# Kernel optimization log

Measured on AMD Instinct MI355X. Metric: run time of the kernel, lower is better.

Reference implementation:

```python
"""One inference step of a hybrid diffusion / flow-matching backbone (DEPTH = 2 layers).

Trunk (shared by both request groups, same parameter arrays):
  layer 0 (even): adaLN-modulated RMSNorm -> ONE combined input projection feeding two parallel
                  head groups: [A] grouped-query attention (8 q heads / 2 kv heads, hd 128, per-head
                  RMS-normalised q/k, 2-D axial rotary on latent tokens, 128-query blocks) and
                  [B] bidirectional HGRN2 (8 heads, state 128x128, lower-bounded forget gates, chunkwise)
                  -> concat -> ONE output projection -> gated residal add;
                  adaLN-modulated RMSNorm -> squared-ReLU MLP (4*D) -> gated residual add
  layer 1 (odd):  adaLN-modulated RMSNorm -> [C] multi-scale centred pooling mixer (windows 2/4/8/16 on
                  four channel groups, minus identity, per-group linear, per-channel scale) -> gated
                  residual; then the squared-ReLU MLP sub-layer
  final RMSNorm.
Context tokens are modulated by c_ctx and read only context tokens; latent tokens are modulated by c
and read latent + cached context (attention: one softmax over latent keys + context keys; HGRN2:
each direction's latent scan starts from that direction's final context state; pooling: latent only).

Inputs:
  x_prompt        (BATCH, SEQ, D_MODEL)             context tokens of new requests (group i)
  x_sample        (DEC_BATCH, DEC_SEQ, D_MODEL)     noisy latent grid tokens (group ii), GRID_W = 64
  cache_k         (DEC_BATCH, N_AB, PAST_LEN, N_KV_HEADS, HEAD_DIM)  cached context keys (q/k-normed, no rotary)
  cache_v         (DEC_BATCH, N_AB, PAST_LEN, N_KV_HEADS, HEAD_DIM)  cached context values
  state_hgrn_fwd  (DEC_BATCH, N_AB, HG_HEADS, HG_DK, HG_DV)   final forward context scan state
  state_hgrn_bwd  (DEC_BATCH, N_AB, HG_HEADS, HG_DK, HG_DV)   final backward context scan state
  c               (DEC_BATCH, D_MODEL)  conditioning vectors;  c_ctx (D_MODEL,) learned context modulation
  (N_AB = (DEPTH+1)//2 = number of even layers) followed by the weights.
Output tuple:
  (y_prompt (BATCH, SEQ, D_MODEL), y_sample (DEC_BATCH, DEC_SEQ, D_MODEL),
   new_k (BATCH, N_AB, SEQ, N_KV_HEADS, HEAD_DIM), new_v (same),
   new_s_fwd (BATCH, N_AB, HG_HEADS, HG_DK, HG_DV), new_s_bwd (same))
"""
import jax, jax.numpy as jnp
from jax import lax

D_MODEL = 2048
BATCH = 16
SEQ = 256
DEPTH = 2
DEC_BATCH = 2
DEC_SEQ = 1024
PAST_LEN = 256

GRID_W = 64
HEAD_DIM = 128
N_Q_HEADS = 8
N_KV_HEADS = 2
Q_PER_KV = N_Q_HEADS // N_KV_HEADS
ATT_WIDTH = N_Q_HEADS * HEAD_DIM
KV_WIDTH = N_KV_HEADS * HEAD_DIM
HG_HEADS = 8
HG_DK = 128
HG_DV = 128
HG_KW = HG_HEADS * HG_DK
HG_VW = HG_HEADS * HG_DV
IN_AB = ATT_WIDTH + 2 * KV_WIDTH + 3 * HG_KW + 2 * HG_VW
MIX_WIDTH = ATT_WIDTH + HG_VW
N_AB_LAYERS = (DEPTH + 1) // 2
N_C_LAYERS = DEPTH // 2
POOL_WINDOWS = (2, 4, 8, 16)
POOL_GROUP = D_MODEL // len(POOL_WINDOWS)
D_FF = 4 * D_MODEL
Q_BLOCK = 128
HG_CHUNK = 16
ROPE_THETA = 10000.0
ROPE_HALF = HEAD_DIM // 2
EPS = 1e-6
N_MOD = 6


def rmsnorm(x, gain):
    xf = x.astype(jnp.float32)
    y = xf * lax.rsqrt(jnp.mean(xf * xf, axis=-1, keepdims=True) + EPS)
    return (y * gain.astype(jnp.float32)).astype(x.dtype)


def adaln_params(cvec, w_ada_l, b_ada_l):
    m = jax.nn.silu(cvec) @ w_ada_l + b_ada_l
    return jnp.split(m[:, None, :], N_MOD, axis=-1)


def modulate(x, gain, shift, scale):
    return rmsnorm(x, gain) * (1 + scale) + shift


def axial_rope(x):
    T = x.shape[1]
    rows = T // GRID_W
    row = jnp.repeat(jnp.arange(rows), GRID_W).astype(jnp.float32)
    col = jnp.tile(jnp.arange(GRID_W), rows).astype(jnp.float32)
    inv = ROPE_THETA ** (-jnp.arange(0, ROPE_HALF, 2, dtype=jnp.float32) / ROPE_HALF)
    ar = row[:, None] * inv
    ac = col[:, None] * inv
    ang = jnp.concatenate([ar, ar, ac, ac], axis=-1)
    bshape = (1, T) + (1,) * (x.ndim - 3) + (HEAD_DIM,)
    cos = jnp.cos(ang).reshape(bshape)
    sin = jnp.sin(ang).reshape(bshape)
    xf = x.astype(jnp.float32)
    a, b, c, d = jnp.split(xf, 4, axis=-1)
    rot = jnp.concatenate([-b, a, -d, c], axis=-1)
    return (xf * cos + rot * sin).astype(x.dtype)


def attend(q, k, v):
    B, Tq = q.shape[0], q.shape[1]
    nb = Tq // Q_BLOCK
    qb = jnp.moveaxis(q.reshape(B, nb, Q_BLOCK, N_KV_HEADS, Q_PER_KV, HEAD_DIM), 1, 0)
    scale = HEAD_DIM ** -0.5

    def one_block(qblk):
        s = jnp.einsum('bqhgd,bkhd->bhgqk', qblk, k).astype(jnp.float32) * scale
        p = jax.nn.softmax(s, axis=-1)
        return jnp.einsum('bhgqk,bkhd->bqhgd', p.astype(v.dtype), v)

    out = lax.map(one_block, qb)
    return jnp.moveaxis(out, 0, 1).reshape(B, Tq, ATT_WIDTH)


def hgrn_scan(q, logf, k, i, s0):
    B, T, H, _ = q.shape
    N = T // HG_CHUNK
    r = lambda a: a.reshape(B, N, HG_CHUNK, H, a.shape[-1])
    q, logf, k, i = r(q), r(logf), r(k), r(i)
    b = jnp.cumsum(logf, axis=2)
    mask = jnp.tril(jnp.ones((HG_CHUNK, HG_CHUNK), dtype=bool))
    diff = b[:, :, :, None] - b[:, :, None]
    decay = jnp.exp(jnp.where(mask[None, None, :, :, None, None], diff, -jnp.inf))
    att = jnp.einsum('bnthd,bnshd,bntshd->bnhts', q, k, decay)
    o = jnp.einsum('bnhts,bnshe->bnthe', att, i)
    b_last = b[:, :, -1]
    dS = jnp.einsum('bnshd,bnshe->bnhde', k * jnp.exp(b_last[:, :, None] - b), i)
    a = jnp.exp(b_last)

    def step(S, xs):
        a_n, dS_n = xs
        return a_n[..., None] * S + dS_n, S

    s_fin, s_starts = lax.scan(step, s0, (jnp.swapaxes(a, 0, 1), jnp.swapaxes(dS, 0, 1)))
    s_starts = jnp.swapaxes(s_starts, 0, 1)
    o = o + jnp.einsum('bnthd,bnhde->bnthe', q * jnp.exp(b), s_starts)
    return o.reshape(B, T, H, i.shape[-1]), s_fin


def mixer_ab(h, w_in, w_out, q_gain, k_gain, o_gain, lb, ctx_k=None, ctx_v=None, s0_f=None, s0_b=None):
    B, T, _ = h.shape
    latent = ctx_k is not None
    sizes = [ATT_WIDTH, KV_WIDTH, KV_WIDTH, HG_KW, HG_KW, HG_KW, HG_VW, HG_VW]
    pts, acc = [], 0
    for s in sizes[:-1]:
        acc += s
        pts.append(acc)
    q, k, v, hq, zf, zb, hi, hg = jnp.split(h @ w_in, pts, axis=-1)
    q = rmsnorm(q.reshape(B, T, N_KV_HEADS, Q_PER_KV, HEAD_DIM), q_gain)
    k = rmsnorm(k.reshape(B, T, N_KV_HEADS, HEAD_DIM), k_gain)
    v = v.reshape(B, T, N_KV_HEADS, HEAD_DIM)
    new_k, new_v = k, v
    if latent:
        q = axial_rope(q)
        k = jnp.concatenate([axial_rope(k), ctx_k.astype(k.dtype)], axis=1)
        v = jnp.concatenate([v, ctx_v.astype(v.dtype)], axis=1)
    att = attend(q, k, v)
    kshape = (B, T, HG_HEADS, HG_DK)
    hq = jax.nn.silu(hq.astype(jnp.float32)).reshape(kshape)
    f_f = lb[0] + (1 - lb[0]) * jax.nn.sigmoid(zf.astype(jnp.float32).reshape(kshape))
    f_b = lb[1] + (1 - lb[1]) * jax.nn.sigmoid(zb.astype(jnp.float32).reshape(kshape))
    iv = hi.astype(jnp.float32).reshape(B, T, HG_HEADS, HG_DV)
    if s0_f is None:
        s0_f = jnp.zeros((B, HG_HEADS, HG_DK, HG_DV), jnp.float32)
        s0_b = jnp.zeros((B, HG_HEADS, HG_DK, HG_DV), jnp.float32)
    o_f, s_f = hgrn_scan(hq, jnp.log(f_f), 1 - f_f, iv, s0_f.astype(jnp.float32))
    fl = lambda a: a[:, ::-1]
    o_b, s_b = hgrn_scan(fl(hq), fl(jnp.log(f_b)), fl(1 - f_b), fl(iv), s0_b.astype(jnp.float32))
    o = o_f + fl(o_b)
    o = rmsnorm(o, o_gain).reshape(B, T, HG_VW) * jax.nn.silu(hg.astype(jnp.float32))
    out = jnp.concatenate([att, o.astype(att.dtype)], axis=-1) @ w_out
    return out, (new_k, new_v, s_f.astype(h.dtype), s_b.astype(h.dtype))


def pool_mixer(h, w_pool_l, scale_l):
    B, T, _ = h.shape
    hf = h.astype(jnp.float32)
    cs = jnp.concatenate([jnp.zeros((B, 1, D_MODEL), jnp.float32), jnp.cumsum(hf, axis=1)], axis=1)
    t = jnp.arange(T)
    outs = []
    for g, w in enumerate(POOL_WINDOWS):
        lo_c, hi_c = g * POOL_GROUP, (g + 1) * POOL_GROUP
        lo = jnp.clip(t - w // 2, 0, T)
        hi = jnp.clip(t + w - w // 2, 0, T)
        csg = cs[:, :, lo_c:hi_c]
        mean = (csg[:, hi] - csg[:, lo]) / (hi - lo).astype(jnp.float32)[None, :, None]
        pooled = (mean - hf[:, :, lo_c:hi_c]).astype(h.dtype)
        outs.append(pooled @ w_pool_l[g])
    return jnp.concatenate(outs, axis=-1) * scale_l


def mlp(h, w1, w2):
    return jnp.square(jax.nn.relu(h @ w1)) @ w2


def setup_inputs(seed: int = 0) -> dict:
    key = jax.random.key(seed)
    ks = jax.random.split(key, 24)
    f32 = jnp.float32
    nrm = lambda k, shape, s=1.0: jax.random.normal(k, shape, f32) * s
    return {
        "x_prompt": nrm(ks[0], (BATCH, SEQ, D_MODEL)),
        "x_sample": nrm(ks[1], (DEC_BATCH, DEC_SEQ, D_MODEL)),
        "cache_k": nrm(ks[2], (DEC_BATCH, N_AB_LAYERS, PAST_LEN, N_KV_HEADS, HEAD_DIM)),
        "cache_v": nrm(ks[3], (DEC_BATCH, N_AB_LAYERS, PAST_LEN, N_KV_HEADS, HEAD_DIM)),
        "state_hgrn_fwd": nrm(ks[4], (DEC_BATCH, N_AB_LAYERS, HG_HEADS, HG_DK, HG_DV), 0.5),
        "state_hgrn_bwd": nrm(ks[5], (DEC_BATCH, N_AB_LAYERS, HG_HEADS, HG_DK, HG_DV), 0.5),
        "c": nrm(ks[6], (DEC_BATCH, D_MODEL)),
        "c_ctx": nrm(ks[7], (D_MODEL,)),
        "w_ada": nrm(ks[8], (DEPTH, D_MODEL, N_MOD * D_MODEL), 0.5 * D_MODEL ** -0.5),
        "b_ada": nrm(ks[9], (DEPTH, N_MOD * D_MODEL), 0.01),
        "norm_mix": 1.0 + nrm(ks[10], (DEPTH, D_MODEL), 0.02),
        "norm_mlp": 1.0 + nrm(ks[11], (DEPTH, D_MODEL), 0.02),
        "w_in_ab": nrm(ks[12], (N_AB_LAYERS, D_MODEL, IN_AB), D_MODEL ** -0.5),
        "w_out_ab": nrm(ks[13], (N_AB_LAYERS, MIX_WIDTH, D_MODEL), MIX_WIDTH ** -0.5),
        "q_norm": 1.0 + nrm(ks[14], (N_AB_LAYERS, HEAD_DIM), 0.02),
        "k_norm": 1.0 + nrm(ks[15], (N_AB_LAYERS, HEAD_DIM), 0.02),
        "hg_norm": 1.0 + nrm(ks[16], (N_AB_LAYERS, HG_DV), 0.02),
        "lb_raw": nrm(ks[17], (2, DEPTH + 1, HG_KW), 0.5),
        "w_pool": nrm(ks[18], (N_C_LAYERS, len(POOL_WINDOWS), POOL_GROUP, POOL_GROUP), POOL_GROUP ** -0.5),
        "pool_scale": 1.0 + nrm(ks[19], (N_C_LAYERS, D_MODEL), 0.1),
        "w_mlp_in": nrm(ks[20], (DEPTH, D_MODEL, D_FF), D_MODEL ** -0.5),
        "w_mlp_out": nrm(ks[21], (DEPTH, D_FF, D_MODEL), D_FF ** -0.5),
        "final_norm": 1.0 + nrm(ks[22], (D_MODEL,), 0.02),
    }


def reference(x_prompt, x_sample, cache_k, cache_v, state_hgrn_fwd, state_hgrn_bwd, c, c_ctx,
              w_ada, b_ada, norm_mix, norm_mlp, w_in_ab, w_out_ab, q_norm, k_norm, hg_norm, lb_raw,
              w_pool, pool_scale, w_mlp_in, w_mlp_out, final_norm):
    lb_all = jnp.cumsum(jax.nn.softmax(lb_raw.astype(jnp.float32), axis=1), axis=1)

    def run_stream(x, cvec, ctx):
        states = []
        for l in range(DEPTH):
            sh1, sc1, g1, sh2, sc2, g2 = adaln_params(cvec, w_ada[l], b_ada[l])
            h = modulate(x, norm_mix[l], sh1, sc1)
            j = l // 2
            if l % 2 == 0:
                lb_l = lb_all[:, l].reshape(2, HG_HEADS, HG_DK)
                if ctx is None:
                    mix, st = mixer_ab(h, w_in_ab[j], w_out_ab[j], q_norm[j], k_norm[j], hg_norm[j], lb_l)
                else:
                    mix, st = mixer_ab(h, w_in_ab[j], w_out_ab[j], q_norm[j], k_norm[j], hg_norm[j], lb_l,
                                       ctx_k=ctx[0][:, j], ctx_v=ctx[1][:, j],
                                       s0_f=ctx[2][:, j], s0_b=ctx[3][:, j])
                states.append(st)
            else:
                mix = pool_mixer(h, w_pool[j], pool_scale[j])
            x = x + g1 * mix
            h = modulate(x, norm_mlp[l], sh2, sc2)
            x = x + g2 * mlp(h, w_mlp_in[l], w_mlp_out[l])
        return rmsnorm(x, final_norm), states

    y_prompt, st_p = run_stream(x_prompt, c_ctx[None, :], None)
    y_sample, _ = run_stream(x_sample, c, (cache_k, cache_v, state_hgrn_fwd, state_hgrn_bwd))

    new_k = jnp.stack([s[0] for s in st_p], axis=1)
    new_v = jnp.stack([s[1] for s in st_p], axis=1)
    new_s_fwd = jnp.stack([s[2] for s in st_p], axis=1)
    new_s_bwd = jnp.stack([s[3] for s in st_p], axis=1)
    return (y_prompt, y_sample, new_k, new_v, new_s_fwd, new_s_bwd)
```

## Files before the change

kernel.hip:

```cpp
#include <hip/hip_runtime.h>
#include <hip/hip_bf16.h>
#include <cstdio>
#include <cstdint>

#ifndef MK_PER_PHASE
#define MK_PER_PHASE 0
#endif

#ifndef REP_PHASE
#define REP_PHASE -1
#endif
constexpr int DM = 2048, NTOK_P = 4096, NTOK_S = 2048, NTOK = 6144, SEQ_P = 256, SEQ_S = 1024, NB_P = 16, NB_S = 2, PAST = 256;
constexpr int IN_AB = 6656, DFF = 8192, NMODC = 12288;
constexpr int C_Q = 0, C_K = 1024, C_V = 1280, C_HQ = 1536, C_ZF = 2560, C_ZB = 3584, C_HI = 4608, C_HG = 5632;
constexpr float EPS = 1e-6f;

#define GAS __attribute__((address_space(1)))
#define LAS __attribute__((address_space(3)))
typedef unsigned short bf16_t;
typedef short bf16x8 __attribute__((ext_vector_type(8)));
typedef short s16x4 __attribute__((ext_vector_type(4)));
typedef float f32x4 __attribute__((ext_vector_type(4)));
typedef float f32x2 __attribute__((ext_vector_type(2)));
typedef float f32x16 __attribute__((ext_vector_type(16)));
typedef unsigned u32x4 __attribute__((ext_vector_type(4)));
typedef unsigned u32x2 __attribute__((ext_vector_type(2)));
typedef __bf16 bf16x2_t __attribute__((ext_vector_type(2)));
typedef GAS unsigned gu32;

__device__ __forceinline__ unsigned cvtpk(float lo, float hi) { f32x2 v = {lo, hi}; bf16x2_t b = __builtin_convertvector(v, bf16x2_t); return __builtin_bit_cast(unsigned, b); }
__device__ __forceinline__ float bf2f(unsigned short u) { return __uint_as_float(((unsigned)u) << 16); }
__device__ __forceinline__ float bflo(unsigned u) { return __uint_as_float(u << 16); }
__device__ __forceinline__ float bfhi(unsigned u) { return __uint_as_float(u & 0xffff0000u); }
__device__ __forceinline__ float siluf(float x) { return x / (1.f + __expf(-x)); }
__device__ __forceinline__ int lane_id() { int l; asm volatile("v_mbcnt_lo_u32_b32 %0, -1, 0\n\tv_mbcnt_hi_u32_b32 %0, -1, %0" : "=v"(l)); return l; }
__device__ __forceinline__ float wave_sum(float v) {
#pragma unroll
    for (int o = 1; o < 64; o <<= 1) v += __shfl_xor(v, o);
    return v;
}
__device__ __forceinline__ float half_sum(float v) {
#pragma unroll
    for (int o = 1; o < 32; o <<= 1) v += __shfl_xor(v, o);
    return v;
}

namespace pg8 {
#define PG8_LAS __attribute__((address_space(3)))
constexpr int BM = 256, BK = 64, HALF = 128, HTB = HALF * BK * 2, STAGE_BYTES = 8 * HTB, NXCD = 8, WGM = 8;
__host__ __device__ __forceinline__ int lds_byte(int r, int c) { const int st = (r >> 4) * 2 + (c >> 5), rr = r & 15, cc = c & 31, ob = rr * 64 + cc * 2; return st * 1024 + (ob ^ (((ob >> 9) & 1) << 5)); }
__host__ __device__ __forceinline__ void stage_rc(int b, int& R, int& C) { const int st = b / 1024, sb = b % 1024, swz = sb ^ (((sb >> 9) & 1) << 5); R = (st >> 1) * 16 + swz / 64; C = (st & 1) * 32 + (swz % 64) / 2; }
__host__ __device__ __forceinline__ int perm32(int rho) { const int n = rho >> 4, i = rho & 15; return 8 * (i >> 2) + 4 * n + (i & 3); }

struct Unit { int pm, pn; };
struct Gemm { const bf16_t* A; const bf16_t* Bt; int M, N, K, lda, ldb, apn_shift, apn_mul; };

struct StaticOrder {
    int nM, nN, nwg, G, c;
    __host__ __device__ void init(int M, int N, int G_, int c_) { nM = M / BM; nN = N / BM; nwg = nM * nN; G = G_; c = c_; }
    __host__ __device__ bool next(int i, Unit& u) const {
        const long L = (long)i * G + c; if (L >= nwg) return false;
        int wgid = (int)L; { const int q = nwg / NXCD, r = nwg % NXCD, xcd = wgid % NXCD, off = wgid / NXCD; wgid = (xcd < r ? xcd * (q + 1) : r * (q + 1) + (xcd - r) * q) + off; }
        const int nig = WGM * nN, gid = wgid / nig, fm = gid * WGM, gsz = (nM - fm) < WGM ? (nM - fm) : WGM;
        u.pm = fm + ((wgid % nig) % gsz); u.pn = (wgid % nig) / gsz; return true;
    }
};

template <class Epi, bool ALIGN_EPI = true>
__device__ __forceinline__ void gemm_phase(PG8_LAS unsigned char* lds, const Gemm g, const StaticOrder& S, const Epi& E) {
    const int tid = threadIdx.x, wid = __builtin_amdgcn_readfirstlane(tid >> 6), lane = tid & 63, wr = wid >> 2, wc = wid & 3, fr = lane & 15, fq = lane >> 4;
    const int K = g.K, nt = K / BK;
    unsigned voffA[2], voffB[2];
#pragma unroll
    for (int i = 0; i < 2; ++i) { int R, C; stage_rc(tid * 16 + i * 8192, R, C); const int Rb = Epi::PERM ? ((R & ~31) + perm32(R & 31)) : R;
        voffA[i] = (unsigned)(R * g.lda + C) * 2u; voffB[i] = (unsigned)(Rb * g.ldb + C) * 2u; }
    const size_t kstep = (size_t)(BK * 2);
    const size_t hstepA = (size_t)HALF * g.lda * 2, hstepB = (size_t)HALF * g.ldb * 2;
    const size_t tstepA = 2 * hstepA, tstepB = 2 * hstepB;
    const unsigned ldsw = (unsigned)wid * 1024u;
    const int aoff = lds_byte(wr * 64 + fr, fq * 8), boff = lds_byte(wc * 32 + fr, fq * 8);
#define PG8_SA(b, h) (((b) * 2 + (h)) * HTB)
#define PG8_SB(b, h) ((4 + (b) * 2 + (h)) * HTB)
#define PG8_STAGE(bufoff, gbase, voff) do { _Pragma("unroll") for (int _i = 0; _i < 2; ++_i) \
        __builtin_amdgcn_global_load_lds((const unsigned*)((const char*)(gbase) + (voff)[_i]), (PG8_LAS unsigned*)(lds + (bufoff) + ldsw + _i * 8192), 16, 0, 0); } while (0)
#define PG8_LDA(dst, b, h) do { _Pragma("unroll") for (int m = 0; m < 4; ++m) _Pragma("unroll") for (int k = 0; k < 2; ++k) dst[m][k] = *(const PG8_LAS bf16x8*)(lds + PG8_SA(b, h) + aoff + m * 2048 + k * 1024); } while (0)
#define PG8_LDB(dst, b, h) do { _Pragma("unroll") for (int n = 0; n < 2; ++n) _Pragma("unroll") for (int k = 0; k < 2; ++k) dst[n][k] = *(const PG8_LAS bf16x8*)(lds + PG8_SB(b, h) + boff + n * 2048 + k * 1024); } while (0)
#define PG8_MMA(ai, bj, At, Bt) do { __builtin_amdgcn_s_setprio(1); _Pragma("unroll") for (int m = 0; m < 4; ++m) _Pragma("unroll") for (int n = 0; n < 2; ++n) _Pragma("unroll") for (int k = 0; k < 2; ++k) \
        acc[ai][bj][m][n] = __builtin_amdgcn_mfma_f32_16x16x32_bf16(Bt[n][k], At[m][k], acc[ai][bj][m][n], 0, 0, 0); __builtin_amdgcn_s_setprio(0); } while (0)
#define PG8_WAIT_V(n) asm volatile("s_waitcnt vmcnt(" #n ")" ::: "memory")
#define PG8_WAIT_L(n) asm volatile("s_waitcnt lgkmcnt(" #n ")" ::: "memory")
#define PG8_BAR __builtin_amdgcn_s_barrier()
#define PG8_SCHED __builtin_amdgcn_sched_barrier(0)
#define PG8_AOFF(u) ((size_t)(((u).pn >> g.apn_shift) * g.apn_mul) * 2)
    Unit cur, nxt; int ui = 0;
    if (!S.next(0, cur)) return;
    f32x4 acc[2][2][4][2];
#pragma unroll
    for (int a = 0; a < 2; ++a)
#pragma unroll
        for (int b = 0; b < 2; ++b)
#pragma unroll
            for (int m = 0; m < 4; ++m)
#pragma unroll
                for (int n = 0; n < 2; ++n) acc[a][b][m][n] = (f32x4){0.f, 0.f, 0.f, 0.f};
    bf16x8 At[4][2], B0[2][2], B1[2][2];
    const char* cA = (const char*)g.A + (size_t)cur.pm * tstepA + PG8_AOFF(cur); const char* cB = (const char*)g.Bt + (size_t)cur.pn * tstepB;
    {
        PG8_STAGE(PG8_SB(0, 0), cB, voffB); PG8_STAGE(PG8_SB(0, 1), cB + hstepB, voffB); PG8_STAGE(PG8_SA(0, 0), cA, voffA); PG8_STAGE(PG8_SA(0, 1), cA + hstepA, voffA);
        if (wr == 1) PG8_BAR;
        PG8_WAIT_V(2); PG8_BAR;
        PG8_STAGE(PG8_SB(1, 0), cB + kstep, voffB); PG8_STAGE(PG8_SA(1, 0), cA + kstep, voffA); PG8_STAGE(PG8_SB(1, 1), cB + hstepB + kstep, voffB);
        PG8_WAIT_V(6); PG8_BAR;
    }
    for (;;) {
        const bool has_next = S.next(ui + 1, nxt);
        const char* nA = has_next ? (const char*)g.A + (size_t)nxt.pm * tstepA + PG8_AOFF(nxt) : cA; const char* nB = has_next ? (const char*)g.Bt + (size_t)nxt.pn * tstepB : cB;
        for (int t = 0; t < nt; t += 2) {
            const bool last = (t == nt - 2);
            const char* a1 = cA + (size_t)(t + 1) * kstep;
            const char* a2 = last ? nA : cA + (size_t)(t + 2) * kstep; const char* b2 = last ? nB : cB + (size_t)(t + 2) * kstep;
            const char* a3 = a2 + kstep; const char* b3 = b2 + kstep;
            PG8_LDB(B0, 0, 0); PG8_LDB(B1, 0, 1); PG8_SCHED; PG8_LDA(At, 0, 0); PG8_STAGE(PG8_SA(1, 1), a1 + hstepA, voffA);
            PG8_WAIT_V(8); PG8_WAIT_L(0); PG8_BAR; PG8_MMA(0, 0, At, B0); PG8_MMA(0, 1, At, B1); PG8_BAR; PG8_SCHED;
            PG8_LDA(At, 0, 1); PG8_STAGE(PG8_SB(0, 0), b2, voffB); PG8_STAGE(PG8_SB(0, 1), b2 + hstepB, voffB); PG8_STAGE(PG8_SA(0, 0), a2, voffA);
            PG8_WAIT_V(8); PG8_WAIT_L(0); PG8_BAR; PG8_MMA(1, 0, At, B0); PG8_MMA(1, 1, At, B1); PG8_BAR; PG8_SCHED;
            PG8_LDB(B0, 1, 0); PG8_LDB(B1, 1, 1); PG8_SCHED; PG8_LDA(At, 1, 0); PG8_STAGE(PG8_SA(0, 1), a2 + hstepA, voffA);
            PG8_WAIT_V(8); PG8_WAIT_L(0); PG8_BAR; PG8_MMA(0, 0, At, B0); PG8_MMA(0, 1, At, B1); PG8_BAR; PG8_SCHED;
            PG8_LDA(At, 1, 1); PG8_STAGE(PG8_SB(1, 0), b3, voffB); PG8_STAGE(PG8_SB(1, 1), b3 + hstepB, voffB); PG8_STAGE(PG8_SA(1, 0), a3, voffA);
            PG8_WAIT_V(8); PG8_WAIT_L(0); PG8_BAR; PG8_MMA(1, 0, At, B0); PG8_MMA(1, 1, At, B1); PG8_BAR; PG8_SCHED;
        }
        if constexpr (ALIGN_EPI) { if (wr == 0) PG8_BAR; }
        E(acc, cur, wr, wc, fr, fq);
        if (!has_next) break;
#pragma unroll
        for (int a = 0; a < 2; ++a)
#pragma unroll
            for (int b = 0; b < 2; ++b)
#pragma unroll
                for (int m = 0; m < 4; ++m)
#pragma unroll
                    for (int n = 0; n < 2; ++n) acc[a][b][m][n] = (f32x4){0.f, 0.f, 0.f, 0.f};
        cur = nxt; cA = nA; cB = nB; ++ui;
        if constexpr (ALIGN_EPI) { if (wr == 1) PG8_BAR; }
    }
    PG8_WAIT_V(0);
    if constexpr (!ALIGN_EPI) { if (wr == 0) PG8_BAR; }
    PG8_BAR;
#undef PG8_SA
#undef PG8_SB
#undef PG8_STAGE
#undef PG8_LDA
#undef PG8_LDB
#undef PG8_MMA
#undef PG8_WAIT_V
#undef PG8_WAIT_L
#undef PG8_BAR
#undef PG8_SCHED
#undef PG8_AOFF
}
}

constexpr size_t MiB = 1u << 20;
constexpr size_t WS_CTL = 0, CTL_ZERO_BYTES = 384 * 1024;
constexpr size_t WS_ROWSS = 64 * 1024;
constexpr size_t WS_SW = 160 * 1024;
constexpr size_t WS_MOD = 1 * MiB;
constexpr size_t WS_WIN = 2 * MiB;
constexpr size_t WS_WOUT = 28 * MiB;
constexpr size_t WS_WPOOL = 36 * MiB;
constexpr size_t WS_WM1 = 38 * MiB;
constexpr size_t WS_WM2 = 102 * MiB;
constexpr size_t WS_H = 166 * MiB;
constexpr size_t WS_ZB = 190 * MiB;
constexpr size_t WS_LF = 268 * MiB;
constexpr size_t WS_QN = 316 * MiB;
constexpr size_t WS_KP = 328 * MiB;
constexpr size_t WS_VP = 330 * MiB;
constexpr size_t WS_KS = 332 * MiB;
constexpr size_t WS_VS = 334 * MiB;
constexpr size_t WS_OF = 336 * MiB;
constexpr size_t WS_OB = 360 * MiB;
constexpr size_t WS_A2 = 384 * MiB;
constexpr size_t WS_XA = 408 * MiB;
constexpr size_t WS_U = 456 * MiB;
constexpr size_t WS_SEND = 552 * MiB;
constexpr size_t WS_LSEG = 560 * MiB;
constexpr size_t WS_END = 561 * MiB;
constexpr int CW_BAR = 1024;

constexpr int RING_BYTES = 131072, LDSCTL_OFF = RING_BYTES, MISC_OFF = LDSCTL_OFF + 320, LDS_BYTES = 147456;
constexpr int NWAVES = 8;

#define RLX_AGENT __ATOMIC_RELAXED, __HIP_MEMORY_SCOPE_AGENT
#define LDS_WAIT() asm volatile("s_waitcnt lgkmcnt(0)" ::: "memory")
#define VM_WAIT() asm volatile("s_waitcnt vmcnt(0)" ::: "memory")

#define XB_TMO      128
#define XB_XCNT(j)  (256  + 64 * (j))
#define XB_XSUB(j)  (1280 + 64 * (j))
#define XB_XGEN(j)  (2304 + 64 * (j))
#define XB_TOP      3328
#define XB_TOPGEN   3392
#define XCD_BAR_WORDS 3456
#define XB_SPIN_CAP (1u << 18)
__device__ __forceinline__ unsigned xb_ld(unsigned* p)              { return __hip_atomic_load(p, __ATOMIC_RELAXED, __HIP_MEMORY_SCOPE_AGENT); }
__device__ __forceinline__ unsigned xb_add(unsigned* p, unsigned v) { return __hip_atomic_fetch_add(p, v, __ATOMIC_RELAXED, __HIP_MEMORY_SCOPE_AGENT); }
__device__ __forceinline__ unsigned xb_xcc_id() { return (unsigned)__builtin_amdgcn_s_getreg((3 << 11) | 20) & 0xFu; }
#define XB_SPIN(cond, bar) do { unsigned _sp = 0; while (cond) { __builtin_amdgcn_s_sleep(1); \
    if ((++_sp & 255u) == 0u) { if (xb_ld(&(bar)[XB_TMO])) break; if (_sp > XB_SPIN_CAP) { atomicAdd(&(bar)[XB_TMO], 1u); break; } } } } while (0)
struct XcdBarrier { unsigned* bar; unsigned x; volatile LAS unsigned* st; };
__device__ __forceinline__ XcdBarrier xcd_barrier_post(unsigned* bar, volatile LAS unsigned* st) {
    XcdBarrier b; b.bar = bar; b.x = xb_xcc_id(); b.st = st;
    if (threadIdx.x == 0) (void)xb_add(&bar[XB_XCNT(b.x)], 1u);
    return b;
}
__device__ __forceinline__ void xcd_barrier_complete(unsigned* bar, unsigned x, unsigned& nloc, unsigned& nx) {
    const unsigned G = gridDim.x * gridDim.y * gridDim.z;
    unsigned sum, cnt, mine, sp = 0u;
    for (;;) {
        sum = 0u; cnt = 0u; mine = 0u;
#pragma unroll
        for (unsigned j = 0; j < 16; ++j) { const unsigned c = xb_ld(&bar[XB_XCNT(j)]); sum += c; cnt += (c > 0u) ? 1u : 0u; mine = (j == x) ? c : mine; }
        if (sum == G) break;
        __builtin_amdgcn_s_sleep(1);
        if ((++sp & 255u) == 0u) { if (xb_ld(&bar[XB_TMO])) break; if (sp > XB_SPIN_CAP) { atomicAdd(&bar[XB_TMO], 1u); break; } }
    }
    nloc = mine > 0u ? mine : 1u; nx = cnt > 0u ? cnt : 1u;
}
__device__ __forceinline__ void xcd_barrier(const XcdBarrier& b) {
    asm volatile("s_waitcnt vmcnt(0)" ::: "memory");
    __syncthreads();
    if (threadIdx.x == 0) {
        unsigned* bar = b.bar;
        __builtin_amdgcn_s_waitcnt(0);
        unsigned nloc = b.st[0], nx = b.st[1];
        if (nloc == 0u) { xcd_barrier_complete(bar, b.x, nloc, nx); b.st[0] = nloc; b.st[1] = nx; }
        const unsigned old = xb_add(&bar[XB_XSUB(b.x)], 1u);
        const unsigned gen = old / nloc;
        if (old + 1u == (gen + 1u) * nloc) {
            __builtin_amdgcn_fence(__ATOMIC_RELEASE, "agent");
            asm volatile("s_waitcnt vmcnt(0)" ::: "memory");
            const unsigned og = xb_add(&bar[XB_TOP], 1u);
            const unsigned tg = og / nx;
            if (og + 1u == (tg + 1u) * nx) xb_add(&bar[XB_TOPGEN], 1u);
            else XB_SPIN(xb_ld(&bar[XB_TOPGEN]) == tg, bar);
            __builtin_amdgcn_fence(__ATOMIC_ACQUIRE, "agent");
            xb_add(&bar[XB_XGEN(b.x)], 1u);
            asm volatile("s_waitcnt vmcnt(0)" ::: "memory");
        } else {
            XB_SPIN(xb_ld(&bar[XB_XGEN(b.x)]) == gen, bar);
            __builtin_amdgcn_fence(__ATOMIC_ACQUIRE, "agent");
            asm volatile("s_waitcnt vmcnt(0)" ::: "memory");
        }
    }
    __syncthreads();
}

struct Args { const float* in[23]; float* out; unsigned char* ws; int ph_lo, ph_hi; };

__device__ __forceinline__ int cvec_of_row(int row) { return row < NTOK_P ? 0 : 1 + ((row - NTOK_P) >> 10); }
__device__ __forceinline__ const float* xin_row(const Args& a, int row) { return row < NTOK_P ? a.in[0] + (size_t)row * DM : a.in[1] + (size_t)(row - NTOK_P) * DM; }

struct EpiIn {
    static constexpr bool PERM = true;
    bf16_t* ZB; float* LF; const float* lb_raw;
    __device__ __forceinline__ void operator()(const f32x4 (&acc)[2][2][4][2], const pg8::Unit& u, int wr, int wc, int fr, int fq) const {
        const int row0 = u.pm * 256 + wr * 64 + fr, colt = u.pn * 256, cl = wc * 32 + 8 * fq;
        if (colt >= C_ZF && colt < C_HI) {
#pragma unroll
            for (int bj = 0; bj < 2; ++bj) {
                const int c2 = colt + bj * 128 + cl - C_ZF, dir = c2 >> 10, ch = c2 & 1023;
                float lb[8];
#pragma unroll
                for (int e = 0; e < 8; ++e) { const float x0 = lb_raw[dir * 3072 + ch + e], x1 = lb_raw[dir * 3072 + 1024 + ch + e], x2 = lb_raw[dir * 3072 + 2048 + ch + e];
                    lb[e] = 1.f / (1.f + __expf(x1 - x0) + __expf(x2 - x0)); }
#pragma unroll
                for (int ai = 0; ai < 2; ++ai)
#pragma unroll
                    for (int m = 0; m < 4; ++m) {
                        float* dst = LF + (size_t)(row0 + ai * 128 + m * 16) * 2048 + c2;
                        f32x4 o[2];
#pragma unroll
                        for (int n = 0; n < 2; ++n)
#pragma unroll
                            for (int e = 0; e < 4; ++e) { const float z = acc[ai][bj][m][n][e], sg = 1.f / (1.f + __expf(-z)), l = lb[n * 4 + e]; o[n][e] = __logf(l + (1.f - l) * sg); }
                        *(f32x4*)dst = o[0]; *(f32x4*)(dst + 4) = o[1];
                    }
            }
        } else {
            const bool act = (colt >= C_HQ && colt < C_ZF) || colt >= C_HG;
#pragma unroll
            for (int ai = 0; ai < 2; ++ai)
#pragma unroll
                for (int m = 0; m < 4; ++m) {
                    bf16_t* rowp = ZB + (size_t)(row0 + ai * 128 + m * 16) * IN_AB + colt + cl;
#pragma unroll
                    for (int bj = 0; bj < 2; ++bj) { f32x4 v0 = acc[ai][bj][m][0], v1 = acc[ai][bj][m][1];
                        if (act) {
#pragma unroll
                            for (int e = 0; e < 4; ++e) { v0[e] = siluf(v0[e]); v1[e] = siluf(v1[e]); } }
                        u32x4 w; w.x = cvtpk(v0[0], v0[1]); w.y = cvtpk(v0[2], v0[3]); w.z = cvtpk(v1[0], v1[1]); w.w = cvtpk(v1[2], v1[3]);
                        *(u32x4*)(rowp + bj * 128) = w; }
                }
        }
    }
};
struct EpiRes {
    static constexpr bool PERM = false;
    const float* baseP; const float* baseS; float* out; const float* gate; const float* pscale;
    bf16_t* XG; const float* ngain; const float* nsc;
    float* rowss;
    __device__ __forceinline__ void operator()(const f32x4 (&acc)[2][2][4][2], const pg8::Unit& u, int wr, int wc, int fr, int fq) const {
        const int col0 = u.pn * 256 + wc * 32 + 4 * fq;
        const int cv = u.pm < 16 ? 0 : 1 + ((u.pm - 16) >> 2);
        const float* gp = gate + (size_t)cv * 2 * NMODC;
        const float* bp = u.pm < 16 ? baseP + (size_t)u.pm * 256 * DM : baseS + (size_t)(u.pm - 16) * 256 * DM;
        float* op = out + (size_t)u.pm * 256 * DM;
        float ss[2][4];
#pragma unroll
        for (int ai = 0; ai < 2; ++ai)
#pragma unroll
            for (int m = 0; m < 4; ++m) ss[ai][m] = 0.f;
#pragma unroll
        for (int bj = 0; bj < 2; ++bj)
#pragma unroll
            for (int n = 0; n < 2; ++n) {
                const int col = col0 + bj * 128 + n * 16;
                f32x4 g4 = *(const f32x4*)(gp + col);
                if (pscale) g4 = g4 * *(const f32x4*)(pscale + col);
                f32x4 gm = {0.f, 0.f, 0.f, 0.f};
                if (XG) gm = *(const f32x4*)(ngain + col) * (*(const f32x4*)(nsc + (size_t)cv * 2 * NMODC + col) + 1.f);
#pragma unroll
                for (int ai = 0; ai < 2; ++ai)
#pragma unroll
                    for (int m = 0; m < 4; ++m) { const size_t off = (size_t)(ai * 128 + wr * 64 + m * 16 + fr) * DM + col;
                        const f32x4 b = *(const f32x4*)(bp + off); const f32x4 x = b + g4 * acc[ai][bj][m][n]; *(f32x4*)(op + off) = x;
                        ss[ai][m] += (x.x * x.x + x.y * x.y) + (x.z * x.z + x.w * x.w);
                        if (XG) { const f32x4 y = x * gm; u32x2 w; w.x = cvtpk(y.x, y.y); w.y = cvtpk(y.z, y.w); *(u32x2*)(XG + (size_t)u.pm * 256 * DM + off) = w; } }
            }
#pragma unroll
        for (int ai = 0; ai < 2; ++ai)
#pragma unroll
            for (int m = 0; m < 4; ++m) { float s = ss[ai][m]; s += __shfl_xor(s, 16); s += __shfl_xor(s, 32);
                if (fq == 0) atomicAdd(rowss + u.pm * 256 + ai * 128 + wr * 64 + m * 16 + fr, s); }
    }
};
struct EpiRelu2 {
    static constexpr bool PERM = true;
    bf16_t* U; const float* rowss; const float* sW;
    __device__ __forceinline__ void operator()(const f32x4 (&acc)[2][2][4][2], const pg8::Unit& u, int wr, int wc, int fr, int fq) const {
        const int row0 = u.pm * 256 + wr * 64 + fr, col0 = u.pn * 256 + wc * 32 + 8 * fq;
        const int cv = u.pm < 16 ? 0 : 1 + ((u.pm - 16) >> 2);
        f32x4 sw[2][2];
#pragma unroll
        for (int bj = 0; bj < 2; ++bj)
#pragma unroll
            for (int n = 0; n < 2; ++n) sw[bj][n] = *(const f32x4*)(sW + (size_t)cv * DFF + col0 + bj * 128 + 4 * n);
#pragma unroll
        for (int ai = 0; ai < 2; ++ai)
#pragma unroll
            for (int m = 0; m < 4; ++m) { const int row = row0 + ai * 128 + m * 16; bf16_t* rowp = U + (size_t)row * DFF + col0;
                const float rs = rsqrtf(rowss[row] * (1.f / DM) + EPS);
#pragma unroll
                for (int bj = 0; bj < 2; ++bj) { f32x4 v0 = acc[ai][bj][m][0] * rs + sw[bj][0], v1 = acc[ai][bj][m][1] * rs + sw[bj][1];
#pragma unroll
                    for (int e = 0; e < 4; ++e) { const float a = fmaxf(v0[e], 0.f), b = fmaxf(v1[e], 0.f); v0[e] = a * a; v1[e] = b * b; }
                    u32x4 w; w.x = cvtpk(v0[0], v0[1]); w.y = cvtpk(v0[2], v0[3]); w.z = cvtpk(v1[0], v1[1]); w.w = cvtpk(v1[2], v1[3]);
                    *(u32x4*)(rowp + bj * 128) = w; } }
    }
};

__device__ __forceinline__ void p0_transpose_item(const float* W, int K, int N, bf16_t* WT, int row_off, LAS float* scr, int item, int lane, const float* shp = nullptr, float* sWp = nullptr) {
    const int nblk = N / 32, kb = item / nblk, nb = item % nblk, k0 = 64 * kb, n0 = 32 * nb;
#pragma unroll 8
    for (int i = 0; i < 32; ++i) { const int kk = 2 * i + (lane >> 5); scr[kk * 33 + (lane & 31)] = W[(size_t)(k0 + kk) * N + n0 + (lane & 31)]; }
    LDS_WAIT(); asm volatile("" ::: "memory");
    if (shp) {
        const float h0 = shp[k0 + lane], h1 = shp[2 * NMODC + k0 + lane], h2 = shp[4 * NMODC + k0 + lane];
        float s0 = 0.f, s1 = 0.f, s2 = 0.f; const int n = lane & 31;
#pragma unroll 4
        for (int k = 0; k < 64; ++k) { const float w = scr[k * 33 + n];
            s0 += w * __builtin_bit_cast(float, __builtin_amdgcn_readlane(__builtin_bit_cast(int, h0), k));
            s1 += w * __builtin_bit_cast(float, __builtin_amdgcn_readlane(__builtin_bit_cast(int, h1), k));
            s2 += w * __builtin_bit_cast(float, __builtin_amdgcn_readlane(__builtin_bit_cast(int, h2), k)); }
        if (lane < 32) { atomicAdd(sWp + n0 + n, s0); atomicAdd(sWp + DFF + n0 + n, s1); atomicAdd(sWp + 2 * DFF + n0 + n, s2); }
    }
    const int c = lane & 7;
#pragma unroll
    for (int j = 0; j < 4; ++j) { const int n = (lane >> 3) + 8 * j; const LAS float* s = scr + (8 * c) * 33 + n;
        u32x4 o; o.x = cvtpk(s[0 * 33], s[1 * 33]); o.y = cvtpk(s[2 * 33], s[3 * 33]); o.z = cvtpk(s[4 * 33], s[5 * 33]); o.w = cvtpk(s[6 * 33], s[7 * 33]);
        *(u32x4*)(WT + (size_t)(row_off + n0 + n) * K + k0 + 8 * c) = o; }
    LDS_WAIT(); asm volatile("" ::: "memory");
}
__device__ __forceinline__ void p0_ada_item(const Args& a, LAS unsigned char* lds, int wi, int tid) {
    LAS float* sc = (LAS float*)lds;
    LAS float* red = (LAS float*)(lds + 24576);
    const int l = wi >> 7, col0 = 96 * (wi & 127);
    for (int i = tid; i < 3 * 2048; i += 512) { const int v = i >> 11, k = i & 2047; const float x = v == 0 ? a.in[7][k] : a.in[6][(v - 1) * 2048 + k]; sc[i] = siluf(x); }
    __syncthreads();
    const int c4 = tid % 24, r = tid / 24;
    if (r < 21) {
        f32x4 a0 = {0.f, 0.f, 0.f, 0.f}, a1 = a0, a2 = a0;
        const float* wp = a.in[8] + (size_t)l * 2048 * NMODC + col0 + 4 * c4;
#pragma unroll 4
        for (int k = r; k < 2048; k += 21) { const f32x4 w = *(const f32x4*)(wp + (size_t)k * NMODC); a0 += w * sc[k]; a1 += w * sc[2048 + k]; a2 += w * sc[4096 + k]; }
        LAS float* rp = red + (r * 24 + c4) * 12;
        *(LAS f32x4*)rp = a0; *(LAS f32x4*)(rp + 4) = a1; *(LAS f32x4*)(rp + 8) = a2;
    }
    __syncthreads();
    if (tid < 288) { const int v = tid / 96, c = tid % 96; float s = 0.f;
        for (int rr = 0; rr < 21; ++rr) s += red[(rr * 24 + (c >> 2)) * 12 + v * 4 + (c & 3)];
        float* mod = (float*)(a.ws + WS_MOD);
        mod[(size_t)v * 2 * NMODC + l * NMODC + col0 + c] = s + a.in[9][l * NMODC + col0 + c]; }
    __syncthreads();
}

constexpr int I_IN = 32 * 208, I_OUT = 32 * 64, I_POOL = 8 * 16, I_M1 = 32 * 256, I_M2 = 128 * 64;
constexpr int R_IN = 0, R_OUT = R_IN + I_IN, R_M1_0 = R_OUT + I_OUT, R_M2_0 = R_M1_0 + I_M1, R_POOL = R_M2_0 + I_M2, R_M1_1 = R_POOL + 4 * I_POOL, R_M2_1 = R_M1_1 + I_M1, R_END = R_M2_1 + I_M2;
__device__ __forceinline__ void transpose_dispatch(const Args& a, int it, LAS float* scr, int lane) {
    unsigned char* ws = a.ws;
    const float* MOD = (const float*)(ws + WS_MOD); float* SW = (float*)(ws + WS_SW);
    if (it < R_OUT) { p0_transpose_item(a.in[12], 2048, IN_AB, (bf16_t*)(ws + WS_WIN), 0, scr, it - R_IN, lane); return; }
    if (it < R_M1_0) { p0_transpose_item(a.in[13], 2048, 2048, (bf16_t*)(ws + WS_WOUT), 0, scr, it - R_OUT, lane); return; }
    if (it < R_M2_0) { p0_transpose_item(a.in[20], 2048, DFF, (bf16_t*)(ws + WS_WM1), 0, scr, it - R_M1_0, lane, MOD + 3 * 2048, SW); return; }
    if (it < R_POOL) { p0_transpose_item(a.in[21], DFF, 2048, (bf16_t*)(ws + WS_WM2), 0, scr, it - R_M2_0, lane); return; }
    if (it < R_M1_1) { const int r = it - R_POOL, g = r / I_POOL; p0_transpose_item(a.in[18] + (size_t)g * 512 * 512, 512, 512, (bf16_t*)(ws + WS_WPOOL), g * 512, scr, r % I_POOL, lane); return; }
    if (it < R_M2_1) { p0_transpose_item(a.in[20] + (size_t)2048 * DFF, 2048, DFF, (bf16_t*)(ws + WS_WM1) + (size_t)DFF * 2048, 0, scr, it - R_M1_1, lane, MOD + NMODC + 3 * 2048, SW + 3 * DFF); return; }
    p0_transpose_item(a.in[21] + (size_t)DFF * 2048, DFF, 2048, (bf16_t*)(ws + WS_WM2) + (size_t)2048 * DFF, 0, scr, it - R_M2_1, lane);
}
__device__ __forceinline__ void bg_transposes(const Args& a, LAS unsigned char* lds, int lo, int hi, int w, int nw, int wave, int lane) {
    LAS float* scr = (LAS float*)(lds + wave * 16384);
    for (int it = lo + w; it < hi; it += nw) transpose_dispatch(a, it, scr, lane);
}

__device__ __forceinline__ void norm_rows_bf16(const Args& a, const float* xa  , const float* gain, int layer, int soff, bf16_t* H, int gw, int ngw, int lane) {
    const float* mod = (const float*)(a.ws + WS_MOD);
    for (int row = gw; row < NTOK; row += ngw) {
        const float* xr = xa ? xa + (size_t)row * DM : xin_row(a, row);
        const float* mp = mod + (size_t)cvec_of_row(row) * 2 * NMODC + layer * NMODC + soff;
        f32x4 v[8]; float ss = 0.f;
#pragma unroll
        for (int j = 0; j < 8; ++j) { v[j] = *(const f32x4*)(xr + 4 * (lane + 64 * j)); ss += v[j].x * v[j].x + v[j].y * v[j].y + v[j].z * v[j].z + v[j].w * v[j].w; }
        const float rstd = rsqrtf(wave_sum(ss) * (1.f / DM) + EPS);
#pragma unroll
        for (int j = 0; j < 8; ++j) { const int c = 4 * (lane + 64 * j);
            const f32x4 g = *(const f32x4*)(gain + c), sh = *(const f32x4*)(mp + c), sc = *(const f32x4*)(mp + 2048 + c);
            const f32x4 y = v[j] * rstd * g * (sc + 1.f) + sh;
            u32x2 w; w.x = cvtpk(y.x, y.y); w.y = cvtpk(y.z, y.w);
            *(u32x2*)(H + (size_t)row * DM + c) = w; }
    }
}
__device__ __forceinline__ void norm_rows_f32(const Args& a, const float* xa, const float* gain, int layer, int soff  , float* O, int gw, int ngw, int lane) {
    const float* mod = (const float*)(a.ws + WS_MOD);
    for (int row = gw; row < NTOK; row += ngw) {
        const float* xr = xa + (size_t)row * DM;
        const float* mp = mod + (size_t)cvec_of_row(row) * 2 * NMODC + layer * NMODC + (soff < 0 ? 0 : soff);
        f32x4 v[8]; float ss = 0.f;
#pragma unroll
        for (int j = 0; j < 8; ++j) { v[j] = *(const f32x4*)(xr + 4 * (lane + 64 * j)); ss += v[j].x * v[j].x + v[j].y * v[j].y + v[j].z * v[j].z + v[j].w * v[j].w; }
        const float rstd = rsqrtf(wave_sum(ss) * (1.f / DM) + EPS);
#pragma unroll
        for (int j = 0; j < 8; ++j) { const int c = 4 * (lane + 64 * j);
            const f32x4 g = *(const f32x4*)(gain + c);
            f32x4 y = v[j] * rstd * g;
            if (soff >= 0) { const f32x4 sh = *(const f32x4*)(mp + c), sc = *(const f32x4*)(mp + 2048 + c); y = y * (sc + 1.f) + sh; }
            *(f32x4*)(O + (size_t)row * DM + c) = y; }
    }
}
template <int HW> __device__ __forceinline__ void pool_out(const LAS float* T, bf16_t* P, int row0, int t0, int Tseq, int cb, int tid) {
    const int cq = tid & 63, tgp = tid >> 6;
#pragma unroll
    for (int j = 0; j < 8; ++j) { const int tl = tgp * 8 + j, t = t0 + tl;
        f32x4 s = {0.f, 0.f, 0.f, 0.f};
#pragma unroll
        for (int d = -HW; d < HW; ++d) { const int u = t + d; const f32x4 v = *(const LAS f32x4*)(T + (tl + 8 + d) * 256 + cq * 4); if (u >= 0 && u < Tseq) s += v; }
        const int lo = max(t - HW, 0), hi = min(t + HW, Tseq);
        const f32x4 x = *(const LAS f32x4*)(T + (tl + 8) * 256 + cq * 4);
        const f32x4 y = s * (1.f / (float)(hi - lo)) - x;
        u32x2 w; w.x = cvtpk(y.x, y.y); w.y = cvtpk(y.z, y.w);
        *(u32x2*)(P + (size_t)(row0 + tl) * DM + cb * 256 + cq * 4) = w; }
}
__device__ __forceinline__ void pool_phase(const Args& a, LAS unsigned char* lds, const float* XA, const float* rowss, bf16_t* P, int bx, int G, int tid) {
    LAS float* T = (LAS float*)lds;
    const float* MOD = (const float*)(a.ws + WS_MOD);
    const int lane = tid & 63, wave = tid >> 6;
    for (int item = bx; item < 768; item += G) {
        const int tt = item >> 3, cb = item & 7, g = cb >> 1, row0 = tt * 64;
        int s0, Tseq;
        if (row0 < NTOK_P) { s0 = row0 & ~255; Tseq = SEQ_P; } else { s0 = NTOK_P + ((row0 - NTOK_P) & ~1023); Tseq = SEQ_S; }
        const int t0 = row0 - s0, c = cb * 256 + lane * 4;
        const float* mp = MOD + (size_t)cvec_of_row(row0) * 2 * NMODC + NMODC;
        const f32x4 gmul = *(const f32x4*)(a.in[10] + 2048 + c) * (*(const f32x4*)(mp + 2048 + c) + 1.f), sh = *(const f32x4*)(mp + c);
        for (int rr = wave; rr < 80; rr += 8) { const int t = t0 - 8 + rr;
            if (t >= 0 && t < Tseq) { const int row = s0 + t; const float rstd = rsqrtf(rowss[row] * (1.f / DM) + EPS);
                const f32x4 x = *(const f32x4*)(XA + (size_t)row * DM + c);
                *(LAS f32x4*)(T + rr * 256 + lane * 4) = x * rstd * gmul + sh; } }
        __syncthreads();
        switch (g) { case 0: pool_out<1>(T, P, row0, t0, Tseq, cb, tid); break; case 1: pool_out<2>(T, P, row0, t0, Tseq, cb, tid); break;
                     case 2: pool_out<4>(T, P, row0, t0, Tseq, cb, tid); break; default: pool_out<8>(T, P, row0, t0, Tseq, cb, tid); break; }
        __syncthreads();
    }
}
__device__ __forceinline__ void final_rows(const float* XA, const float* rowss, const float* gain, float* O, int gw, int ngw, int lane) {
    for (int row = gw; row < NTOK; row += ngw) { const float rstd = rsqrtf(rowss[row] * (1.f / DM) + EPS);
#pragma unroll
        for (int j = 0; j < 8; ++j) { const int c = 4 * (lane + 64 * j);
            *(f32x4*)(O + (size_t)row * DM + c) = *(const f32x4*)(XA + (size_t)row * DM + c) * rstd * *(const f32x4*)(gain + c); } }
}

__device__ __forceinline__ void post_token(const Args& a, int row, int lane) {
    const bf16_t* ZB = (const bf16_t*)(a.ws + WS_ZB);
    bf16_t* QN = (bf16_t*)(a.ws + WS_QN);
    const bool samp = row >= NTOK_P;
    const int bb = samp ? (row - NTOK_P) >> 10 : row >> 8, t = samp ? (row - NTOK_P) & 1023 : row & 255;
    const int e0 = (lane & 31) * 4, hsel = lane >> 5;
    const int sect = e0 >> 5;
    float cs[4], sn[4];
    if (samp) {
        const float pos = (float)((sect < 2) ? (t >> 6) : (t & 63));
#pragma unroll
        for (int i = 0; i < 4; ++i) { const int j = (e0 + i) & 31; const float inv = exp2f(-(float)j * 0.41524101186092033f); const float ang = pos * inv; cs[i] = __cosf(ang); sn[i] = __sinf(ang); }
    }
#pragma unroll
    for (int p = 0; p < 6; ++p) {
        const int col = p * 256 + lane * 4;
        const u32x2 raw = *(const u32x2*)(ZB + (size_t)row * IN_AB + col);
        float y[4] = {bflo(raw.x), bfhi(raw.x), bflo(raw.y), bfhi(raw.y)};
        if (p < 5) {
            const float ss = half_sum(y[0] * y[0] + y[1] * y[1] + y[2] * y[2] + y[3] * y[3]);
            const float rstd = rsqrtf(ss * (1.f / 128.f) + EPS);
            const f32x4 g = *(const f32x4*)((p < 4 ? a.in[14] : a.in[15]) + e0);
            y[0] *= rstd * g.x; y[1] *= rstd * g.y; y[2] *= rstd * g.z; y[3] *= rstd * g.w;
        }
        if (!samp && p >= 4) {
            float* o = a.out + (p == 4 ? 12582912 : 13631488) + (size_t)row * 256 + lane * 4;
            *(f32x4*)o = (f32x4){y[0], y[1], y[2], y[3]};
        }
        if (samp && p < 5) {
#pragma unroll
            for (int i = 0; i < 4; ++i) { const float py = __shfl_xor(y[i], 8); const float rot = (sect & 1) ? py : -py; y[i] = y[i] * cs[i] + rot * sn[i]; }
        }
        u32x2 w; w.x = cvtpk(y[0], y[1]); w.y = cvtpk(y[2], y[3]);
        if (p < 4) *(u32x2*)(QN + (size_t)row * 1024 + col) = w;
        else {
            bf16_t* dst;
            if (samp) dst = (bf16_t*)(a.ws + (p == 4 ? WS_KS : WS_VS)) + ((size_t)(bb * 2 + hsel) * 1280 + t) * 128 + e0;
            else      dst = (bf16_t*)(a.ws + (p == 4 ? WS_KP : WS_VP)) + ((size_t)(bb * 2 + hsel) * 256 + t) * 128 + e0;
            *(u32x2*)dst = w;
        }
    }
}
__device__ __forceinline__ void cache_item(const Args& a, int item, int lane) {
    const int which = item >> 9, b = (item >> 8) & 1, t = item & 255, hsel = lane >> 5, e0 = (lane & 31) * 4;
    const f32x4 v = *(const f32x4*)(a.in[2 + which] + ((size_t)(b * 256 + t) * 2 + hsel) * 128 + e0);
    bf16_t* dst = (bf16_t*)(a.ws + (which == 0 ? WS_KS : WS_VS)) + ((size_t)(b * 2 + hsel) * 1280 + 1024 + t) * 128 + e0;
    u32x2 w; w.x = cvtpk(v.x, v.y); w.y = cvtpk(v.z, v.w);
    *(u32x2*)dst = w;
}
__device__ __forceinline__ void combine_token(const Args& a, int row, int lane) {
    const float* OF = (const float*)(a.ws + WS_OF); const float* OB = (const float*)(a.ws + WS_OB);
    const bf16_t* ZB = (const bf16_t*)(a.ws + WS_ZB); bf16_t* A2 = (bf16_t*)(a.ws + WS_A2);
    const int e0 = (lane & 31) * 4;
    const f32x4 g = *(const f32x4*)(a.in[16] + e0);
#pragma unroll
    for (int p = 0; p < 4; ++p) {
        const int col = p * 256 + lane * 4;
        const f32x4 o = *(const f32x4*)(OF + (size_t)row * 1024 + col) + *(const f32x4*)(OB + (size_t)row * 1024 + col);
        const float ss = half_sum(o.x * o.x + o.y * o.y + o.z * o.z + o.w * o.w);
        const float rstd = rsqrtf(ss * (1.f / 128.f) + EPS);
        const u32x2 raw = *(const u32x2*)(ZB + (size_t)row * IN_AB + C_HG + col);
        const f32x4 y = o * rstd * g * (f32x4){bflo(raw.x), bfhi(raw.x), bflo(raw.y), bfhi(raw.y)};
        u32x2 w; w.x = cvtpk(y.x, y.y); w.y = cvtpk(y.z, y.w);
        *(u32x2*)(A2 + (size_t)row * DM + 1024 + col) = w;
    }
}

constexpr int HG_ROW = 136, HG_TROW = 40;
constexpr int HG_QI = 0, HG_KI = 32 * HG_ROW * 2, HG_QS = 2 * 32 * HG_ROW * 2, HG_KST = 3 * 32 * HG_ROW * 2, HG_IT = HG_KST + 128 * HG_TROW * 2, HG_A = HG_IT + 128 * HG_TROW * 2, HG_GT = HG_A + 512, HG_SEQ_BYTES = HG_GT + 4096;
static_assert(HG_SEQ_BYTES % 16 == 0 && 2 * HG_SEQ_BYTES <= RING_BYTES, "hgrn lds");
__device__ __forceinline__ int crow(int r, int hi) { return (r & 3) + 8 * (r >> 2) + 4 * hi; }
__device__ __forceinline__ int kpos(int k) { const int kp = k & 15; return (k & 16) + (((kp >> 2) & 1) << 3) + ((kp >> 3) << 2) + (kp & 3); }
#define MFMA32(a, b, c) __builtin_amdgcn_mfma_f32_32x32x16_bf16((a), (b), (c), 0, 0, 0)
__device__ __forceinline__ bf16x8 pack8(const f32x16& x, int s) {
    u32x4 p; p.x = cvtpk(x[8 * s], x[8 * s + 1]); p.y = cvtpk(x[8 * s + 2], x[8 * s + 3]); p.z = cvtpk(x[8 * s + 4], x[8 * s + 5]); p.w = cvtpk(x[8 * s + 6], x[8 * s + 7]);
    return __builtin_bit_cast(bf16x8, p);
}
struct HgRegs { f32x4 lf[4]; u32x2 qv[4], iv[4]; };
__device__ __forceinline__ void hg_load(HgRegs& R, const float* LF, const bf16_t* ZB, int rowbase, int dir, int hh, int cg, int tg, int ch) {
#pragma unroll
    for (int jj = 0; jj < 4; ++jj) { const int j = 4 * tg + jj;
        const int row = rowbase + (dir == 0 ? 32 * ch + j : 32 * (7 - ch) + 31 - j);
        R.lf[jj] = *(const f32x4*)(LF + (size_t)row * 2048 + dir * 1024 + hh * 128 + 4 * cg);
        R.qv[jj] = *(const u32x2*)(ZB + (size_t)row * IN_AB + C_HQ + hh * 128 + 4 * cg);
        R.iv[jj] = *(const u32x2*)(ZB + (size_t)row * IN_AB + C_HI + hh * 128 + 4 * cg); }
}
__device__ __forceinline__ void hg_chunk(const HgRegs& R, f32x16 (&S)[4], f32x4& ltot, LAS unsigned char* L, float* OUT, int rowbase, int dir, int hh, int ch,
                                         int cg, int tg, int r32, int hi, int e0) {
    f32x4 cb[4]; cb[0] = R.lf[0]; cb[1] = cb[0] + R.lf[1]; cb[2] = cb[1] + R.lf[2]; cb[3] = cb[2] + R.lf[3];
    *(LAS f32x4*)(L + HG_GT + (tg * 128 + 4 * cg) * 4) = cb[3];
    __syncthreads();
    f32x4 off = {0.f, 0.f, 0.f, 0.f}, bm = off, bl = off;
#pragma unroll
    for (int g = 0; g < 8; ++g) { const f32x4 t4 = *(const LAS f32x4*)(L + HG_GT + (g * 128 + 4 * cg) * 4); if (g < tg) off += t4; if (g < 4) bm += t4; bl += t4; }
    ltot += bl;
    f32x4 em, elm;
#pragma unroll
    for (int c = 0; c < 4; ++c) { em[c] = __expf(bm[c]); elm[c] = __expf(bl[c] - bm[c]); }
    if (tg == 0) { f32x4 av;
#pragma unroll
        for (int c = 0; c < 4; ++c) av[c] = __expf(bl[c]);
        *(LAS f32x4*)(L + HG_A + 16 * cg) = av; }
    float kS_[4][4], iv_[4][4];
#pragma unroll
    for (int jj = 0; jj < 4; ++jj) {
        const int j = 4 * tg + jj;
        const float q4[4] = {bflo(R.qv[jj].x), bfhi(R.qv[jj].x), bflo(R.qv[jj].y), bfhi(R.qv[jj].y)};
        iv_[jj][0] = bflo(R.iv[jj].x); iv_[jj][1] = bfhi(R.iv[jj].x); iv_[jj][2] = bflo(R.iv[jj].y); iv_[jj][3] = bfhi(R.iv[jj].y);
        float qI[4], qS[4], kI[4];
#pragma unroll
        for (int c = 0; c < 4; ++c) {
            const float b = off[c] + cb[jj][c];
            const float E1 = __expf(fminf(fmaxf(b - bm[c], -80.f), 80.f)), R1 = 1.f / E1;
            const float kk = 1.f - __expf(R.lf[jj][c]);
            qI[c] = q4[c] * E1; qS[c] = qI[c] * em[c];
            kI[c] = kk * R1; kS_[jj][c] = kI[c] * elm[c];
        }
        u32x2 w; w.x = cvtpk(qI[0], qI[1]); w.y = cvtpk(qI[2], qI[3]);
        *(LAS u32x2*)(L + HG_QI + (j * HG_ROW + 4 * cg) * 2) = w;
        w.x = cvtpk(kI[0], kI[1]); w.y = cvtpk(kI[2], kI[3]);
        *(LAS u32x2*)(L + HG_KI + (j * HG_ROW + 4 * cg) * 2) = w;
        w.x = cvtpk(qS[0], qS[1]); w.y = cvtpk(qS[2], qS[3]);
        *(LAS u32x2*)(L + HG_QS + (j * HG_ROW + (4 * cg & ~31) + kpos(4 * cg & 31)) * 2) = w;
    }
    {
        const int p0 = kpos(4 * tg);
#pragma unroll
        for (int c = 0; c < 4; ++c) { u32x2 w; w.x = cvtpk(kS_[0][c], kS_[1][c]); w.y = cvtpk(kS_[2][c], kS_[3][c]);
            *(LAS u32x2*)(L + HG_KST + ((4 * cg + c) * HG_TROW + p0) * 2) = w;
            w.x = cvtpk(iv_[0][c], iv_[1][c]); w.y = cvtpk(iv_[2][c], iv_[3][c]);
            *(LAS u32x2*)(L + HG_IT + ((4 * cg + c) * HG_TROW + p0) * 2) = w; }
    }
    __syncthreads();
    f32x16 x;
#pragma unroll
    for (int i = 0; i < 16; ++i) x[i] = 0.f;
#pragma unroll
    for (int ks = 0; ks < 8; ++ks) {
        const bf16x8 fa = *(const LAS bf16x8*)(L + HG_KI + (r32 * HG_ROW + 16 * ks + 8 * hi) * 2);
        const bf16x8 fb = *(const LAS bf16x8*)(L + HG_QI + (r32 * HG_ROW + 16 * ks + 8 * hi) * 2);
        x = MFMA32(fa, fb, x);
    }
#pragma unroll
    for (int i = 0; i < 16; ++i) x[i] = (crow(i, hi) <= r32) ? x[i] : 0.f;
    f32x16 y;
#pragma unroll
    for (int i = 0; i < 16; ++i) y[i] = 0.f;
    bf16x8 fi[2];
#pragma unroll
    for (int ks = 0; ks < 2; ++ks) {
        fi[ks] = *(const LAS bf16x8*)(L + HG_IT + ((e0 + r32) * HG_TROW + 16 * ks + 8 * hi) * 2);
        y = MFMA32(fi[ks], pack8(x, ks), y);
    }
#pragma unroll
    for (int db = 0; db < 4; ++db)
#pragma unroll
        for (int ks = 0; ks < 2; ++ks) {
            const bf16x8 fq_ = *(const LAS bf16x8*)(L + HG_QS + (r32 * HG_ROW + 32 * db + 16 * ks + 8 * hi) * 2);
            y = MFMA32(pack8(S[db], ks), fq_, y);
        }
    {
        const int row = rowbase + (dir == 0 ? 32 * ch + r32 : 32 * (7 - ch) + 31 - r32);
        float* op = OUT + (size_t)row * 1024 + hh * 128 + e0 + 4 * hi;
#pragma unroll
        for (int g4 = 0; g4 < 4; ++g4) *(f32x4*)(op + 8 * g4) = (f32x4){y[4 * g4], y[4 * g4 + 1], y[4 * g4 + 2], y[4 * g4 + 3]};
    }
#pragma unroll
    for (int db = 0; db < 4; ++db) {
#pragma unroll
        for (int g4 = 0; g4 < 4; ++g4) { const f32x4 a4 = *(const LAS f32x4*)(L + HG_A + (32 * db + 8 * g4 + 4 * hi) * 4);
#pragma unroll
            for (int c = 0; c < 4; ++c) S[db][4 * g4 + c] *= a4[c]; }
#pragma unroll
        for (int ks = 0; ks < 2; ++ks) {
            const bf16x8 fk = *(const LAS bf16x8*)(L + HG_KST + ((32 * db + r32) * HG_TROW + 16 * ks + 8 * hi) * 2);
            S[db] = MFMA32(fk, fi[ks], S[db]);
        }
    }
}
__device__ __forceinline__ void hgrn_task(const Args& a, LAS unsigned char* lds0, int task, int tid) {
    const bool samp = task < 64;
    const int bb = samp ? task >> 5 : (task - 64) >> 3, hh = samp ? (task >> 2) & 7 : task & 7, seg = task & 3;
    const int rowbase = samp ? NTOK_P + bb * SEQ_S + seg * 256 : bb * SEQ_P;
    const int dir = tid >> 8, tl = tid & 255, lane = tid & 63, wq = (tid >> 6) & 3, r32 = lane & 31, hi = lane >> 5;
    LAS unsigned char* L = lds0 + dir * HG_SEQ_BYTES;
    const bf16_t* ZB = (const bf16_t*)(a.ws + WS_ZB); const float* LF = (const float*)(a.ws + WS_LF);
    float* OUT = (float*)(a.ws + (dir == 0 ? WS_OF : WS_OB));
    const int cg = tl & 31, tg = tl >> 5, e0 = 32 * wq;
    f32x16 S[4];
    const bool has_init = samp && (dir == 0 ? seg == 0 : seg == 3);
    if (has_init) { const float* s0 = a.in[4 + dir] + (size_t)(bb * 8 + hh) * 16384;
#pragma unroll
        for (int db = 0; db < 4; ++db)
#pragma unroll
            for (int i = 0; i < 16; ++i) S[db][i] = s0[(size_t)(32 * db + crow(i, hi)) * 128 + e0 + r32];
    } else {
#pragma unroll
        for (int db = 0; db < 4; ++db)
#pragma unroll
            for (int i = 0; i < 16; ++i) S[db][i] = 0.f;
    }
    f32x4 ltot = {0.f, 0.f, 0.f, 0.f};
    HgRegs RA, RB;
    hg_load(RA, LF, ZB, rowbase, dir, hh, cg, tg, 0);
    hg_load(RB, LF, ZB, rowbase, dir, hh, cg, tg, 1);
#pragma unroll 1
    for (int ch = 0; ch < 8; ch += 2) {
        hg_chunk(RA, S, ltot, L, OUT, rowbase, dir, hh, ch, cg, tg, r32, hi, e0);
        if (ch + 2 < 8) hg_load(RA, LF, ZB, rowbase, dir, hh, cg, tg, ch + 2);
        hg_chunk(RB, S, ltot, L, OUT, rowbase, dir, hh, ch + 1, cg, tg, r32, hi, e0);
        if (ch + 3 < 8) hg_load(RB, LF, ZB, rowbase, dir, hh, cg, tg, ch + 3);
    }
    if (!samp) { float* so = a.out + (dir == 0 ? 14680064 : 16777216) + (size_t)(bb * 8 + hh) * 16384;
#pragma unroll
        for (int db = 0; db < 4; ++db)
#pragma unroll
            for (int i = 0; i < 16; ++i) so[(size_t)(32 * db + crow(i, hi)) * 128 + e0 + r32] = S[db][i];
    } else {
        const size_t sidx = (size_t)(((bb * 8 + hh) * 2 + dir) * 4 + seg);
        float* so = (float*)(a.ws + WS_SEND) + sidx * 16384;
#pragma unroll
        for (int db = 0; db < 4; ++db)
#pragma unroll
            for (int i = 0; i < 16; ++i) so[(size_t)(32 * db + crow(i, hi)) * 128 + e0 + r32] = S[db][i];
        if (tg == 0) *(f32x4*)((float*)(a.ws + WS_LSEG) + sidx * 128 + 4 * cg) = ltot;
    }
    __syncthreads();
}
constexpr int FX_QS = 0, FX_GT = 32 * HG_ROW * 2, FX_DIR_BYTES = FX_GT + 4096, FX_Z = 2 * FX_DIR_BYTES, FX_ZROW = 132, FX_RED = FX_Z + 32 * FX_ZROW * 4, FX_BYTES = FX_RED + 512;
__device__ __forceinline__ void hgfix_task(const Args& a, LAS unsigned char* lds0, int task, int tid) {
    const int bb = task >> 5, hh = (task >> 2) & 7, seg = task & 3;
    const int rowbase = NTOK_P + bb * SEQ_S + seg * 256;
    const int dir = tid >> 8, tl = tid & 255, lane = tid & 63, wq = (tid >> 6) & 3, r32 = lane & 31, hi = lane >> 5;
    LAS unsigned char* L = lds0 + dir * FX_DIR_BYTES;
    const bf16_t* ZB = (const bf16_t*)(a.ws + WS_ZB); const float* LF = (const float*)(a.ws + WS_LF);
    const float* OIN = (const float*)(a.ws + (dir == 0 ? WS_OF : WS_OB));
    bf16_t* A2 = (bf16_t*)(a.ws + WS_A2);
    const int cg = tl & 31, tg = tl >> 5, e0 = 32 * wq;
    const size_t sbase = (size_t)((bb * 8 + hh) * 2 + dir) * 4;
    const float* SEND = (const float*)(a.ws + WS_SEND); const float* LSEG = (const float*)(a.ws + WS_LSEG);
    f32x16 S[4];
#pragma unroll
    for (int db = 0; db < 4; ++db)
#pragma unroll
        for (int i = 0; i < 16; ++i) S[db][i] = 0.f;
    const int nfold = dir == 0 ? seg : 3 - seg;
    for (int f = 0; f < nfold; ++f) { const int j = dir == 0 ? f : 3 - f;
        const float* sp = SEND + (sbase + j) * 16384; const float* lp = LSEG + (sbase + j) * 128;
#pragma unroll
        for (int db = 0; db < 4; ++db)
#pragma unroll
            for (int g4 = 0; g4 < 4; ++g4) { const f32x4 l4 = *(const f32x4*)(lp + 32 * db + 8 * g4 + 4 * hi);
#pragma unroll
                for (int c = 0; c < 4; ++c) { const int i = 4 * g4 + c; S[db][i] = S[db][i] * __expf(l4[c]) + sp[(size_t)(32 * db + crow(i, hi)) * 128 + e0 + r32]; } }
    }
    bf16x8 sf[4][2];
#pragma unroll
    for (int db = 0; db < 4; ++db)
#pragma unroll
        for (int ks = 0; ks < 2; ++ks) sf[db][ks] = pack8(S[db], ks);
    f32x4 run = {0.f, 0.f, 0.f, 0.f}, ltot = {0.f, 0.f, 0.f, 0.f};
    if (dir == 1) ltot = *(const f32x4*)(LSEG + (sbase + seg) * 128 + 4 * cg);
    const f32x4 gn0 = *(const f32x4*)(a.in[16] + e0 + 4 * hi), gn1 = *(const f32x4*)(a.in[16] + e0 + 4 * hi + 8), gn2 = *(const f32x4*)(a.in[16] + e0 + 4 * hi + 16), gn3 = *(const f32x4*)(a.in[16] + e0 + 4 * hi + 24);
#pragma unroll 1
    for (int ch = 0; ch < 8; ++ch) {
        f32x4 lf[4]; u32x2 qv[4];
#pragma unroll
        for (int jj = 0; jj < 4; ++jj) { const int row = rowbase + 32 * ch + 4 * tg + jj;
            lf[jj] = *(const f32x4*)(LF + (size_t)row * 2048 + dir * 1024 + hh * 128 + 4 * cg);
            qv[jj] = *(const u32x2*)(ZB + (size_t)row * IN_AB + C_HQ + hh * 128 + 4 * cg); }
        f32x4 cb[4]; cb[0] = lf[0]; cb[1] = cb[0] + lf[1]; cb[2] = cb[1] + lf[2]; cb[3] = cb[2] + lf[3];
        *(LAS f32x4*)(L + FX_GT + (tg * 128 + 4 * cg) * 4) = cb[3];
        __syncthreads();
        f32x4 off = {0.f, 0.f, 0.f, 0.f}, bl = off;
#pragma unroll
        for (int g = 0; g < 8; ++g) { const f32x4 t4 = *(const LAS f32x4*)(L + FX_GT + (g * 128 + 4 * cg) * 4); if (g < tg) off += t4; bl += t4; }
#pragma unroll
        for (int jj = 0; jj < 4; ++jj) { const int j = 4 * tg + jj;
            const float q4[4] = {bflo(qv[jj].x), bfhi(qv[jj].x), bflo(qv[jj].y), bfhi(qv[jj].y)};
            float qB[4];
#pragma unroll
            for (int c = 0; c < 4; ++c) { const float incl = run[c] + off[c] + cb[jj][c];
                const float B = dir == 0 ? incl : ltot[c] - (incl - lf[jj][c]);
                qB[c] = q4[c] * __expf(B); }
            u32x2 w; w.x = cvtpk(qB[0], qB[1]); w.y = cvtpk(qB[2], qB[3]);
            *(LAS u32x2*)(L + FX_QS + (j * HG_ROW + (4 * cg & ~31) + kpos(4 * cg & 31)) * 2) = w; }
        run += bl;
        __syncthreads();
        f32x16 y;
#pragma unroll
        for (int i = 0; i < 16; ++i) y[i] = 0.f;
        if (nfold > 0) {
#pragma unroll
            for (int db = 0; db < 4; ++db)
#pragma unroll
                for (int ks = 0; ks < 2; ++ks) { const bf16x8 fq_ = *(const LAS bf16x8*)(L + FX_QS + (r32 * HG_ROW + 32 * db + 16 * ks + 8 * hi) * 2); y = MFMA32(sf[db][ks], fq_, y); }
        }
        const int row = rowbase + 32 * ch + r32;
        const float* ip = OIN + (size_t)row * 1024 + hh * 128 + e0 + 4 * hi;
        f32x4 z[4];
#pragma unroll
        for (int g4 = 0; g4 < 4; ++g4) z[g4] = *(const f32x4*)(ip + 8 * g4) + (f32x4){y[4 * g4], y[4 * g4 + 1], y[4 * g4 + 2], y[4 * g4 + 3]};
        LAS float* Z = (LAS float*)(lds0 + FX_Z);
        if (dir == 1) {
#pragma unroll
            for (int g4 = 0; g4 < 4; ++g4) *(LAS f32x4*)(Z + r32 * FX_ZROW + e0 + 4 * hi + 8 * g4) = z[g4]; }
        __syncthreads();
        float ssq = 0.f;
        if (dir == 0) {
#pragma unroll
            for (int g4 = 0; g4 < 4; ++g4) { z[g4] += *(const LAS f32x4*)(Z + r32 * FX_ZROW + e0 + 4 * hi + 8 * g4); ssq += (z[g4].x * z[g4].x + z[g4].y * z[g4].y) + (z[g4].z * z[g4].z + z[g4].w * z[g4].w); }
            ssq += __shfl_xor(ssq, 32);
            if (hi == 0) ((LAS float*)(lds0 + FX_RED))[wq * 32 + r32] = ssq;
        }
        __syncthreads();
        if (dir == 0) {
            const LAS float* red = (const LAS float*)(lds0 + FX_RED);
            const float tot = (red[r32] + red[32 + r32]) + (red[64 + r32] + red[96 + r32]);
            const float rstd = rsqrtf(tot * (1.f / 128.f) + EPS);
            const bf16_t* hgp = ZB + (size_t)row * IN_AB + C_HG + hh * 128 + e0 + 4 * hi;
            bf16_t* op = A2 + (size_t)row * DM + 1024 + hh * 128 + e0 + 4 * hi;
            const f32x4 gn[4] = {gn0, gn1, gn2, gn3};
#pragma unroll
            for (int g4 = 0; g4 < 4; ++g4) { const u32x2 raw = *(const u32x2*)(hgp + 8 * g4);
                const f32x4 o = z[g4] * rstd * gn[g4] * (f32x4){bflo(raw.x), bfhi(raw.x), bflo(raw.y), bfhi(raw.y)};
                u32x2 w; w.x = cvtpk(o.x, o.y); w.y = cvtpk(o.z, o.w); *(u32x2*)(op + 8 * g4) = w; }
        }
    }
    __syncthreads();
}

namespace att {
constexpr int D = 128, NW = 8, QBLK = 32, KVBLK = 64;
constexpr float SCALE = 0.088388347648318440f;
constexpr float THR = 0.f;
constexpr int LDQ = 1024, LDK = 128, LDO = 2048;
constexpr int SHM_V = KVBLK * D * 2, SHM_K = KVBLK * D * 2, SHM_ATTN = 2 * SHM_V + 2 * SHM_K + NW * 64 * 4;
#define KSWZ(row, colB) ((row) * 256 + ((colB) ^ (((row) & 7) << 4)))
#define SBAR() __builtin_amdgcn_sched_barrier(0)
__device__ __forceinline__ unsigned cvtpk_a(float lo, float hi) { unsigned r; asm volatile("v_cvt_pk_bf16_f32 %0, %1, %2" : "=v"(r) : "v"(lo), "v"(hi)); return r; }
__device__ __forceinline__ void partialSM(f32x16& p0, f32x16& p1, float& m_reg, float& mn, float& alpha) {
  constexpr float C = SCALE * 1.4426950408889634f;
  float pmax = p0[0]; for (int r = 1; r < 16; ++r) pmax = fmaxf(pmax, p0[r]); for (int r = 0; r < 16; ++r) pmax = fmaxf(pmax, p1[r]);
  { auto rr = __builtin_amdgcn_permlane32_swap(__float_as_uint(pmax), __float_as_uint(pmax), false, false);
    pmax = fmaxf(__uint_as_float(rr[0]), __uint_as_float(rr[1])); }
  if (__builtin_expect(__all(pmax - m_reg <= THR / SCALE), 1)) { mn = m_reg; alpha = 1.f; }
  else { mn = fmaxf(m_reg, pmax); alpha = __builtin_amdgcn_exp2f((m_reg - mn) * C); m_reg = mn; }
  float mnC = -mn * C;
  for (int r = 0; r < 16; ++r) p0[r] = fmaf(p0[r], C, mnC); for (int r = 0; r < 16; ++r) p1[r] = fmaf(p1[r], C, mnC);
  for (int r = 0; r < 16; ++r) p0[r] = __builtin_amdgcn_exp2f(p0[r]);
}
__device__ __forceinline__ void finishSM(f32x16& p0, f32x16& p1, float alpha, float& l_reg, bf16x8& pa0, bf16x8& pa1, bf16x8& pa2, bf16x8& pa3) {
  for (int r = 0; r < 16; ++r) p1[r] = __builtin_amdgcn_exp2f(p1[r]);
  float ps = 0; for (int r = 0; r < 16; ++r) ps += p0[r]; for (int r = 0; r < 16; ++r) ps += p1[r];
  { auto rr = __builtin_amdgcn_permlane32_swap(__float_as_uint(ps), __float_as_uint(ps), false, false);
    ps = __uint_as_float(rr[0]) + __uint_as_float(rr[1]); }
  l_reg = l_reg * alpha + ps;
#define PK4(P, BASE, OUT) do { unsigned a0 = cvtpk_a(P[BASE + 0], P[BASE + 1]), a1 = cvtpk_a(P[BASE + 2], P[BASE + 3]);   \
    unsigned b0 = cvtpk_a(P[BASE + 4], P[BASE + 5]), b1 = cvtpk_a(P[BASE + 6], P[BASE + 7]);                              \
    auto r0 = __builtin_amdgcn_permlane32_swap(a0, b0, false, false); auto r1 = __builtin_amdgcn_permlane32_swap(a1, b1, false, false); \
    u32x4 w = {r0[0], r1[0], r0[1], r1[1]}; OUT = *reinterpret_cast<bf16x8*>(&w); } while (0)
  PK4(p0, 0, pa0); PK4(p0, 8, pa1); PK4(p1, 0, pa2); PK4(p1, 8, pa3);
#undef PK4
}
__device__ __forceinline__ void qkt(f32x16& p0, f32x16& p1, const bf16_t* Ks, const bf16x8* qr, int r32, int hi) {
  p0 = f32x16{}; p1 = f32x16{};
  for (int d0 = 0; d0 < 8; ++d0) { int cb = (d0 * 16 + hi * 8) * 2;
    bf16x8 b0 = *reinterpret_cast<const bf16x8*>((const char*)Ks + KSWZ(r32, cb));
    bf16x8 b1 = *reinterpret_cast<const bf16x8*>((const char*)Ks + KSWZ(32 + r32, cb));
    p0 = __builtin_amdgcn_mfma_f32_32x32x16_bf16(b0, qr[d0], p0, 0, 0, 0);
    p1 = __builtin_amdgcn_mfma_f32_32x32x16_bf16(b1, qr[d0], p1, 0, 0, 0); }
}
__device__ __forceinline__ int v_st(int k, int c) { const int kk = (k & ~0xC) | ((k & 4) << 1) | ((k & 8) >> 1); return ((kk >> 3) * 4 + (c >> 5)) * 512 + ((kk & 7) * 32 + (c & 31)) * 2; }
__device__ __forceinline__ int v_rd_base(int lane) { return ((lane & 3) << 3) | (((lane >> 2) & 3) << 6) | (((lane >> 4) & 1) << 5) | (((lane >> 5) & 1) << 8); }
constexpr int v_rd_off(int d0, int ks, int half) { return d0 * 512 + ks * 4096 + half * 2048; }
template <int OFF> __device__ __forceinline__ s16x4 tr_read(int vb) {
  s16x4 r; asm volatile("ds_read_b64_tr_b16 %0, %1 offset:%2" : "=&v"(r) : "v"(vb), "i"(OFF) : "memory"); return r;
}
template <int D0> __device__ __forceinline__ void pv_one(f32x16& od, int vb, bf16x8 pa0, bf16x8 pa1, bf16x8 pa2, bf16x8 pa3) {
  const s16x4 l0 = tr_read<v_rd_off(D0, 0, 0)>(vb), h0 = tr_read<v_rd_off(D0, 0, 1)>(vb), l1 = tr_read<v_rd_off(D0, 1, 0)>(vb), h1 = tr_read<v_rd_off(D0, 1, 1)>(vb);
  const s16x4 l2 = tr_read<v_rd_off(D0, 2, 0)>(vb), h2 = tr_read<v_rd_off(D0, 2, 1)>(vb), l3 = tr_read<v_rd_off(D0, 3, 0)>(vb), h3 = tr_read<v_rd_off(D0, 3, 1)>(vb);
  asm volatile("s_waitcnt lgkmcnt(0)" ::: "memory"); SBAR();
#define PK(L, H) (bf16x8){L[0], L[1], L[2], L[3], H[0], H[1], H[2], H[3]}
  od = __builtin_amdgcn_mfma_f32_32x32x16_bf16(pa0, PK(l0, h0), od, 0, 0, 0);
  od = __builtin_amdgcn_mfma_f32_32x32x16_bf16(pa1, PK(l1, h1), od, 0, 0, 0);
  od = __builtin_amdgcn_mfma_f32_32x32x16_bf16(pa2, PK(l2, h2), od, 0, 0, 0);
  od = __builtin_amdgcn_mfma_f32_32x32x16_bf16(pa3, PK(l3, h3), od, 0, 0, 0);
#undef PK
}
__device__ __forceinline__ void pv_d0(f32x16* o, int vb, bf16x8 pa0, bf16x8 pa1, bf16x8 pa2, bf16x8 pa3) {
  pv_one<0>(o[0], vb, pa0, pa1, pa2, pa3); pv_one<1>(o[1], vb, pa0, pa1, pa2, pa3); pv_one<2>(o[2], vb, pa0, pa1, pa2, pa3); pv_one<3>(o[3], vb, pa0, pa1, pa2, pa3);
}
__device__ __forceinline__ void attn_dense_body(const bf16_t* __restrict__ Qb, const bf16_t* __restrict__ Kh, const bf16_t* __restrict__ Vh,
                                                bf16_t* __restrict__ Ob, int seq, char* lds) {
  const int tid = threadIdx.x, wid = tid >> 6, lane = tid & 63, r32 = lane & 31, hi = lane >> 5;
  bf16_t* V_lds = (bf16_t*)lds; bf16_t* K_lds = (bf16_t*)(lds + 2 * SHM_V);
  float* ws = (float*)(lds + 2 * SHM_V + 2 * SHM_K) + wid * 64; float* li_l = ws; float* al_l = ws + 32;
  float m_reg = -1e30f, l_reg = 0; f32x16 o[4] = {}; bf16x8 qr[8];
  const bf16_t* Qw = Qb + (long)(wid * QBLK + r32) * LDQ + hi * 8;
#pragma unroll
  for (int d0 = 0; d0 < 8; ++d0) qr[d0] = *reinterpret_cast<const bf16x8*>(Qw + d0 * 16);
  const int sr = tid >> 4, sc = (tid & 15) * 8, vst0 = v_st(sr, sc), vst1 = v_st(32 + sr, sc);
  const int vb0 = (int)(uintptr_t)V_lds + v_rd_base(lane);
  struct { bf16x8 vs0, vs1, ks0, ks1; } sr_[2];
#define LD8(p) (*reinterpret_cast<const bf16x8*>(p))
#define SLOAD(i, k0) do { sr_[i].vs0 = LD8(&Vh[(long)((k0) + sr) * LDK + sc]); sr_[i].vs1 = LD8(&Vh[(long)((k0) + 32 + sr) * LDK + sc]); \
    sr_[i].ks0 = LD8(&Kh[(long)((k0) + sr) * LDK + sc]); sr_[i].ks1 = LD8(&Kh[(long)((k0) + 32 + sr) * LDK + sc]); } while (0)
#define SWRITE(b, i) do { *(bf16x8*)((char*)V_lds + (b) * SHM_V + vst0) = sr_[i].vs0;          \
    *(bf16x8*)((char*)V_lds + (b) * SHM_V + vst1) = sr_[i].vs1; int kc = sc * 2;               \
    *(bf16x8*)((char*)K_lds + (b) * SHM_K + KSWZ(sr, kc)) = sr_[i].ks0;                       \
    *(bf16x8*)((char*)K_lds + (b) * SHM_K + KSWZ(32 + sr, kc)) = sr_[i].ks1; } while (0)
#define SWAIT() asm volatile("s_waitcnt vmcnt(4)" ::: "memory")
#define RESC(a) do { if (__any((a) < 1.f)) { if (hi == 0) al_l[r32] = (a); asm volatile("s_waitcnt lgkmcnt(0)" ::: "memory"); \
    for (int d = 0; d < 4; ++d) for (int r = 0; r < 16; ++r) o[d][r] *= al_l[crow(r, hi)]; } } while (0)
  f32x16 pA0, pA1, pB0, pB1; float mnA, mnB, alA, alB; bf16x8 pa0, pa1, pa2, pa3; const int NT = seq / KVBLK;
  constexpr int SE = 0, SO = 1;
  SLOAD(SE, 0); asm volatile("s_waitcnt vmcnt(0)" ::: "memory"); SWRITE(0, SE); __syncthreads();
  qkt(pA0, pA1, K_lds, qr, r32, hi); partialSM(pA0, pA1, m_reg, mnA, alA);
  SLOAD(SO, KVBLK); if (2 < NT) SLOAD(SE, 2 * KVBLK);
  SWAIT(); SWRITE(1, SO); __syncthreads();
  for (int j = 1; j + 1 < NT; j += 2) {
    SBAR(); qkt(pB0, pB1, (bf16_t*)((char*)K_lds + SHM_K), qr, r32, hi);
    finishSM(pA0, pA1, alA, l_reg, pa0, pa1, pa2, pa3); SBAR();
    SLOAD(SO, (j + 2) * KVBLK); SBAR();
    pv_d0(o, vb0, pa0, pa1, pa2, pa3); partialSM(pB0, pB1, m_reg, mnB, alB);
    __syncthreads(); SWAIT(); SWRITE(0, SE);
    RESC(alB); __syncthreads();
    SBAR(); qkt(pA0, pA1, K_lds, qr, r32, hi);
    finishSM(pB0, pB1, alB, l_reg, pa0, pa1, pa2, pa3); SBAR();
    if (j + 3 < NT) SLOAD(SE, (j + 3) * KVBLK); SBAR();
    pv_d0(o, vb0 + (int)SHM_V, pa0, pa1, pa2, pa3); partialSM(pA0, pA1, m_reg, mnA, alA);
    __syncthreads(); SWAIT(); SWRITE(1, SO);
    RESC(alA); __syncthreads();
  }
  SBAR(); qkt(pB0, pB1, (bf16_t*)((char*)K_lds + SHM_K), qr, r32, hi);
  finishSM(pA0, pA1, alA, l_reg, pa0, pa1, pa2, pa3); SBAR();
  pv_d0(o, vb0, pa0, pa1, pa2, pa3); partialSM(pB0, pB1, m_reg, mnB, alB);
  __syncthreads(); RESC(alB);
  finishSM(pB0, pB1, alB, l_reg, pa0, pa1, pa2, pa3); SBAR();
  pv_d0(o, vb0 + (int)SHM_V, pa0, pa1, pa2, pa3);
  if (hi == 0) li_l[r32] = l_reg; asm volatile("s_waitcnt lgkmcnt(0)" ::: "memory");
  float rli[16];
#pragma unroll
  for (int r = 0; r < 16; ++r) rli[r] = __builtin_amdgcn_rcpf(li_l[crow(r, hi)]);
  bf16_t* Ow = Ob + (long)(wid * QBLK) * LDO;
#pragma unroll
  for (int r = 0; r < 16; ++r) { int orow = crow(r, hi);
    for (int d0 = 0; d0 < 4; ++d0) { const float v = o[d0][r] * rli[r]; Ow[(long)orow * LDO + d0 * 32 + r32] = (bf16_t)(cvtpk(v, v) & 0xffffu); } }
  __syncthreads();
#undef LD8
#undef SLOAD
#undef SWRITE
#undef SWAIT
#undef RESC
}
#undef SBAR
}

constexpr int N_PHASES = 13;
__global__ void __launch_bounds__(NWAVES * 64, 2) fwd_kernel(Args args) {
    extern __shared__ __attribute__((aligned(16))) unsigned char lds_raw[];
    LAS unsigned char* lds = (LAS unsigned char*)lds_raw;
    volatile LAS unsigned* MISC = (volatile LAS unsigned*)(lds + MISC_OFF);
    const int tid = threadIdx.x, wave = __builtin_amdgcn_readfirstlane(tid >> 6);
    const int G = gridDim.x, bx = blockIdx.x;
    const int gw = bx * NWAVES + wave, NGW = G * NWAVES;
#define lane lane_id()
    gu32* ctl = (gu32*)(args.ws + WS_CTL);
    for (int u = tid; u < (LDS_BYTES - LDSCTL_OFF) / 4; u += NWAVES * 64) ((LAS unsigned*)(lds + LDSCTL_OFF))[u] = 0u;
    __syncthreads();
    XcdBarrier bar; bar.bar = (unsigned*)(ctl + CW_BAR); bar.x = 0; bar.st = nullptr;
    if (!MK_PER_PHASE) bar = xcd_barrier_post((unsigned*)(ctl + CW_BAR), MISC + 8);
    const int lo = args.ph_lo, hi = args.ph_hi;
#define IN(k) (lo <= (k) && (k) < hi)
#define SEAM(k) do { if (IN(k) && IN((k) + 1)) xcd_barrier(bar); } while (0)
#define W_IN ((bf16_t*)(args.ws + WS_WIN))
#define W_OUT ((bf16_t*)(args.ws + WS_WOUT))
#define W_POOL ((bf16_t*)(args.ws + WS_WPOOL))
#define W_M1 ((bf16_t*)(args.ws + WS_WM1))
#define W_M2 ((bf16_t*)(args.ws + WS_WM2))
#define Hb ((bf16_t*)(args.ws + WS_H))
#define ZB ((bf16_t*)(args.ws + WS_ZB))
#define LFb ((float*)(args.ws + WS_LF))
#define A2 ((bf16_t*)(args.ws + WS_A2))
#define XA ((float*)(args.ws + WS_XA))
#define Ub ((bf16_t*)(args.ws + WS_U))
#define MOD ((const float*)(args.ws + WS_MOD))
#define ROWSS ((float*)(args.ws + WS_ROWSS))
#define SW ((float*)(args.ws + WS_SW))
#define IDLE_FIRST(nwg) (((nwg) % G) ? ((nwg) % G) : 0)

    if (IN(0)) {
        const int hG = G / 2;
        if (bx < hG) { for (int wi = bx; wi < 128; wi += hG) p0_ada_item(args, lds, wi, tid); }
        else bg_transposes(args, lds, R_IN, R_OUT, (bx - hG) * NWAVES + wave, (G - hG) * NWAVES, wave, lane);
    }
    SEAM(0);
    if (IN(1)) norm_rows_bf16(args, nullptr, args.in[10], 0, 0, Hb, gw, NGW, lane);
    SEAM(1);
    if (IN(2)) { pg8::Gemm g{Hb, W_IN, NTOK, IN_AB, 2048, 2048, 2048, 0, 0}; pg8::StaticOrder S; S.init(NTOK, IN_AB, G, bx);
        EpiIn E{ZB, LFb, args.in[17]}; pg8::gemm_phase<EpiIn>(lds, g, S, E);
        const int f = IDLE_FIRST(624); if (bx >= f) bg_transposes(args, lds, R_OUT, R_M2_0, (bx - f) * NWAVES + wave, (G - f) * NWAVES, wave, lane); }
    SEAM(2);
    if (IN(3)) {
        if (bx < 192) hgrn_task(args, lds, bx, tid);
        else { const int w = (bx - 192) * NWAVES + wave, nw = (G - 192) * NWAVES;
            for (int row = w; row < NTOK; row += nw) post_token(args, row, lane);
            for (int it = w; it < 1024; it += nw) cache_item(args, it, lane); }
    }
    SEAM(3);
    if (IN(4)) {
        if (bx < 192) { const int u = bx;
            const bf16_t *Q, *K, *V; bf16_t* O; int seq;
            if (u < 64) { const int b = u >> 5, h = (u >> 2) & 7, qb = u & 3; const size_t row0 = NTOK_P + b * SEQ_S + qb * 256;
                Q = (const bf16_t*)(args.ws + WS_QN) + row0 * 1024 + h * 128; O = A2 + row0 * DM + h * 128;
                K = (const bf16_t*)(args.ws + WS_KS) + (size_t)(b * 2 + (h >> 2)) * 1280 * 128; V = (const bf16_t*)(args.ws + WS_VS) + (size_t)(b * 2 + (h >> 2)) * 1280 * 128; seq = 1280; }
            else { const int v = u - 64, b = v >> 3, h = v & 7; const size_t row0 = b * 256;
                Q = (const bf16_t*)(args.ws + WS_QN) + row0 * 1024 + h * 128; O = A2 + row0 * DM + h * 128;
                K = (const bf16_t*)(args.ws + WS_KP) + (size_t)(b * 2 + (h >> 2)) * 256 * 128; V = (const bf16_t*)(args.ws + WS_VP) + (size_t)(b * 2 + (h >> 2)) * 256 * 128; seq = 256; }
            att::attn_dense_body(Q, K, V, O, seq, (char*)lds_raw);
        }
        if (bx >= 192) { for (int t = bx - 192; t < 64; t += G - 192) hgfix_task(args, lds, t, tid);
            for (int row = (bx - 192) * NWAVES + wave; row < NTOK_P; row += (G - 192) * NWAVES) combine_token(args, row, lane); }
        else if (bx >= 64) bg_transposes(args, lds, R_M2_0, R_POOL, (bx - 64) * NWAVES + wave, 128 * NWAVES, wave, lane);
    }
    SEAM(4);
    if (IN(5)) { pg8::Gemm g{A2, W_OUT, NTOK, DM, 2048, 2048, 2048, 0, 0}; pg8::StaticOrder S; S.init(NTOK, DM, G, bx);
        EpiRes E{args.in[0], args.in[1], XA, MOD + 2 * 2048, nullptr, Hb, args.in[11], MOD + 4 * 2048, ROWSS}; pg8::gemm_phase<EpiRes>(lds, g, S, E);
        const int f = IDLE_FIRST(192); if (bx >= f) for (int wi = 128 + (bx - f); wi < 256; wi += G - f) p0_ada_item(args, lds, wi, tid); }
    SEAM(5);
    if (IN(6)) { pg8::Gemm g{Hb, W_M1, NTOK, DFF, 2048, 2048, 2048, 0, 0}; pg8::StaticOrder S; S.init(NTOK, DFF, G, bx);
        EpiRelu2 E{Ub, ROWSS, SW}; pg8::gemm_phase<EpiRelu2>(lds, g, S, E); }
    SEAM(6);
    if (IN(7)) { pg8::Gemm g{Ub, W_M2, NTOK, DM, DFF, DFF, DFF, 0, 0}; pg8::StaticOrder S; S.init(NTOK, DM, G, bx);
        EpiRes E{XA, XA + (size_t)NTOK_P * DM, XA, MOD + 5 * 2048, nullptr, nullptr, nullptr, nullptr, ROWSS + NTOK}; pg8::gemm_phase<EpiRes>(lds, g, S, E);
        const int f = IDLE_FIRST(192); if (bx >= f) bg_transposes(args, lds, R_POOL, R_END, (bx - f) * NWAVES + wave, (G - f) * NWAVES, wave, lane); }
    SEAM(7);
    if (IN(8)) pool_phase(args, lds, XA, ROWSS + NTOK, Hb, bx, G, tid);
    SEAM(8);
    if (IN(9)) { pg8::Gemm g{Hb, W_POOL, NTOK, DM, 512, 2048, 512, 1, 512}; pg8::StaticOrder S; S.init(NTOK, DM, G, bx);
        EpiRes E{XA, XA + (size_t)NTOK_P * DM, XA, MOD + NMODC + 2 * 2048, args.in[19], A2, args.in[11] + 2048, MOD + NMODC + 4 * 2048, ROWSS + 2 * NTOK}; pg8::gemm_phase<EpiRes>(lds, g, S, E); }
    SEAM(9);
    if (IN(10)) { pg8::Gemm g{A2, W_M1 + (size_t)DFF * 2048, NTOK, DFF, 2048, 2048, 2048, 0, 0}; pg8::StaticOrder S; S.init(NTOK, DFF, G, bx);
        EpiRelu2 E{Ub, ROWSS + 2 * NTOK, SW + 3 * DFF}; pg8::gemm_phase<EpiRelu2>(lds, g, S, E); }
    SEAM(10);
    if (IN(11)) { pg8::Gemm g{Ub, W_M2 + (size_t)2048 * DFF, NTOK, DM, DFF, DFF, DFF, 0, 0}; pg8::StaticOrder S; S.init(NTOK, DM, G, bx);
        EpiRes E{XA, XA + (size_t)NTOK_P * DM, XA, MOD + NMODC + 5 * 2048, nullptr, nullptr, nullptr, nullptr, ROWSS + 3 * NTOK}; pg8::gemm_phase<EpiRes>(lds, g, S, E); }
    SEAM(11);
    if (IN(12)) final_rows(XA, ROWSS + 3 * NTOK, args.in[22], args.out, gw, NGW, lane);
#undef IN
#undef SEAM
#undef IDLE_FIRST
#undef lane
#undef W_IN
#undef W_OUT
#undef W_POOL
#undef W_M1
#undef W_M2
#undef Hb
#undef ZB
#undef LFb
#undef A2
#undef XA
#undef Ub
#undef MOD
#undef ROWSS
#undef SW
}

extern "C" void kernel_launch(void* const* d_in, const int* in_sizes, int n_in, void* d_out, int out_size, void* d_ws, size_t ws_size, hipStream_t stream) {
    static int grid = 0;
    if (grid == 0) {
        if (n_in != 23 || out_size != 18874368 || ws_size < WS_END) { fprintf(stderr, "kernel_launch: unexpected shapes (n_in %d out %d ws %zu)\n", n_in, out_size, ws_size); grid = -1; return; }
        int dev = 0, cus = 0;
        if (hipGetDevice(&dev) != hipSuccess || hipDeviceGetAttribute(&cus, hipDeviceAttributeMultiprocessorCount, dev) != hipSuccess) { grid = -1; return; }
        if (hipFuncSetAttribute((const void*)fwd_kernel, hipFuncAttributeMaxDynamicSharedMemorySize, LDS_BYTES) != hipSuccess) { fprintf(stderr, "kernel_launch: hipFuncSetAttribute failed\n"); grid = -1; return; }
        int per_cu = 0;
        if (hipOccupancyMaxActiveBlocksPerMultiprocessor(&per_cu, (const void*)fwd_kernel, NWAVES * 64, LDS_BYTES) != hipSuccess || per_cu < 1) fprintf(stderr, "kernel_launch: occupancy query says %d\n", per_cu);
        (void)hipGetLastError();
        if (cus != 256) { fprintf(stderr, "kernel_launch: built for a 256-CU device, found %d CUs\n", cus); grid = -1; return; }
        grid = cus;
    }
    if (grid < 0) return;
    (void)hipMemsetAsync((char*)d_ws + WS_CTL, 0, CTL_ZERO_BYTES, stream);
    Args a{};
    for (int i = 0; i < 23; ++i) a.in[i] = (const float*)d_in[i];
    a.out = (float*)d_out; a.ws = (unsigned char*)d_ws;
#if MK_PER_PHASE
    for (int p = 0; p < N_PHASES; ++p) { a.ph_lo = p; a.ph_hi = p + 1; hipLaunchKernelGGL(fwd_kernel, dim3(grid), dim3(NWAVES * 64), LDS_BYTES, stream, a);
        if (p == REP_PHASE) hipLaunchKernelGGL(fwd_kernel, dim3(grid), dim3(NWAVES * 64), LDS_BYTES, stream, a); }
#else
    a.ph_lo = 0; a.ph_hi = N_PHASES;
    hipLaunchKernelGGL(fwd_kernel, dim3(grid), dim3(NWAVES * 64), LDS_BYTES, stream, a);
#endif
}
```

Measured before the change: 1.323 ms.

## Split-K the last MLP down-projection and rebalance phase-3/4 background work

The final MLP down-projection GEMM now uses a split-K schedule. Workgroups past the tile count compute the last quarter of K into a fp32 partial buffer and signal per-tile flags, and the owning workgroup spins on the flag and adds the partial before its epilogue. Post-token and cache work in phase 3 is now spread over all waves, and the transposes move from phase 4 to phase 3. Several kernels also prefetch global loads into registers ahead of use (pooling, rotary, HGRN fixup), fully unroll the HGRN chunk loop, and replace divisions with rcp intrinsics. The spin-wait and extra workspace add synchronization risk and memory traffic, and the prefetching raises register pressure.

```diff
diff --git a/kernel.hip b/kernel.hip
--- a/kernel.hip
+++ b/kernel.hip
@@ -32,7 +32,7 @@
 __device__ __forceinline__ float bf2f(unsigned short u) { return __uint_as_float(((unsigned)u) << 16); }
 __device__ __forceinline__ float bflo(unsigned u) { return __uint_as_float(u << 16); }
 __device__ __forceinline__ float bfhi(unsigned u) { return __uint_as_float(u & 0xffff0000u); }
-__device__ __forceinline__ float siluf(float x) { return x / (1.f + __expf(-x)); }
+__device__ __forceinline__ float siluf(float x) { return x * __builtin_amdgcn_rcpf(1.f + __expf(-x)); }
 __device__ __forceinline__ int lane_id() { int l; asm volatile("v_mbcnt_lo_u32_b32 %0, -1, 0\n\tv_mbcnt_hi_u32_b32 %0, -1, %0" : "=v"(l)); return l; }
 __device__ __forceinline__ float wave_sum(float v) {
 #pragma unroll
@@ -52,24 +52,50 @@
 __host__ __device__ __forceinline__ void stage_rc(int b, int& R, int& C) { const int st = b / 1024, sb = b % 1024, swz = sb ^ (((sb >> 9) & 1) << 5); R = (st >> 1) * 16 + swz / 64; C = (st & 1) * 32 + (swz % 64) / 2; }
 __host__ __device__ __forceinline__ int perm32(int rho) { const int n = rho >> 4, i = rho & 15; return 8 * (i >> 2) + 4 * n + (i & 3); }
 
-struct Unit { int pm, pn; };
+struct Unit { int pm, pn, kt0, nkt, role, pidx; };
 struct Gemm { const bf16_t* A; const bf16_t* Bt; int M, N, K, lda, ldb, apn_shift, apn_mul; };
+struct PartCtx { float* part; unsigned* flags; unsigned epoch; };
 
 struct StaticOrder {
-    int nM, nN, nwg, G, c;
-    __host__ __device__ void init(int M, int N, int G_, int c_) { nM = M / BM; nN = N / BM; nwg = nM * nN; G = G_; c = c_; }
+    int nM, nN, nwg, G, c, nkt;
+    __host__ __device__ void init(int M, int N, int K, int G_, int c_) { nM = M / BM; nN = N / BM; nwg = nM * nN; G = G_; c = c_; nkt = K / BK; }
+    __host__ __device__ void unit_of(int L, Unit& u) const {
+        int wgid = L; { const int q = nwg / NXCD, r = nwg % NXCD, xcd = wgid % NXCD, off = wgid / NXCD; wgid = (xcd < r ? xcd * (q + 1) : r * (q + 1) + (xcd - r) * q) + off; }
+        const int nig = WGM * nN, gid = wgid / nig, fm = gid * WGM, gsz = (nM - fm) < WGM ? (nM - fm) : WGM;
+        u.pm = fm + ((wgid % nig) % gsz); u.pn = (wgid % nig) / gsz;
+    }
     __host__ __device__ bool next(int i, Unit& u) const {
         const long L = (long)i * G + c; if (L >= nwg) return false;
-        int wgid = (int)L; { const int q = nwg / NXCD, r = nwg % NXCD, xcd = wgid % NXCD, off = wgid / NXCD; wgid = (xcd < r ? xcd * (q + 1) : r * (q + 1) + (xcd - r) * q) + off; }
-        const int nig = WGM * nN, gid = wgid / nig, fm = gid * WGM, gsz = (nM - fm) < WGM ? (nM - fm) : WGM;
-        u.pm = fm + ((wgid % nig) % gsz); u.pn = (wgid % nig) / gsz; return true;
+        unit_of((int)L, u); u.kt0 = 0; u.nkt = nkt; u.role = 0; u.pidx = 0; return true;
     }
 };
-
-template <class Epi, bool ALIGN_EPI = true>
-__device__ __forceinline__ void gemm_phase(PG8_LAS unsigned char* lds, const Gemm g, const StaticOrder& S, const Epi& E) {
+struct SplitOrder {
+    StaticOrder S;
+    __host__ __device__ void init(int M, int N, int K, int G_, int c_) { S.init(M, N, K, G_, c_); }
+    __host__ __device__ bool next(int i, Unit& u) const {
+        const int q = S.nkt / 4;
+        if (S.c < S.nwg) { if (i > 0) return false; S.unit_of(S.c, u); u.kt0 = 0; u.nkt = 3 * q; u.role = 1; u.pidx = S.c; return true; }
+        if (i >= 3) return false;
+        const int L = 3 * (S.c - S.nwg) + i; if (L >= S.nwg) return false;
+        S.unit_of(L, u); u.kt0 = 3 * q; u.nkt = q; u.role = 2; u.pidx = L; return true;
+    }
+};
+struct TailSplitOrder {
+    StaticOrder S;
+    __host__ __device__ void init(int M, int N, int K, int G_, int c_) { S.init(M, N, K, G_, c_); }
+    __host__ __device__ bool next(int i, Unit& u) const {
+        if (i < 2) return S.next(i, u);
+        if (i > 2) return false;
+        const int r = S.nwg - 2 * S.G, p = S.c >> 1; if (p >= r) return false;
+        S.unit_of(2 * S.G + p, u); const int h = S.nkt / 2;
+        if (S.c & 1) { u.kt0 = h; u.nkt = h; u.role = 2; } else { u.kt0 = 0; u.nkt = h; u.role = 1; }
+        u.pidx = p; return true;
+    }
+};
+
+template <class Epi, class Sched, bool ALIGN_EPI = true>
+__device__ __forceinline__ void gemm_phase(PG8_LAS unsigned char* lds, const Gemm g, const Sched& S, const Epi& E, const PartCtx pc = PartCtx{nullptr, nullptr, 0u}) {
     const int tid = threadIdx.x, wid = __builtin_amdgcn_readfirstlane(tid >> 6), lane = tid & 63, wr = wid >> 2, wc = wid & 3, fr = lane & 15, fq = lane >> 4;
-    const int K = g.K, nt = K / BK;
     unsigned voffA[2], voffB[2];
 #pragma unroll
     for (int i = 0; i < 2; ++i) { int R, C; stage_rc(tid * 16 + i * 8192, R, C); const int Rb = Epi::PERM ? ((R & ~31) + perm32(R & 31)) : R;
@@ -104,7 +130,7 @@
 #pragma unroll
                 for (int n = 0; n < 2; ++n) acc[a][b][m][n] = (f32x4){0.f, 0.f, 0.f, 0.f};
     bf16x8 At[4][2], B0[2][2], B1[2][2];
-    const char* cA = (const char*)g.A + (size_t)cur.pm * tstepA + PG8_AOFF(cur); const char* cB = (const char*)g.Bt + (size_t)cur.pn * tstepB;
+    const char* cA = (const char*)g.A + (size_t)cur.pm * tstepA + PG8_AOFF(cur) + (size_t)cur.kt0 * kstep; const char* cB = (const char*)g.Bt + (size_t)cur.pn * tstepB + (size_t)cur.kt0 * kstep;
     {
         PG8_STAGE(PG8_SB(0, 0), cB, voffB); PG8_STAGE(PG8_SB(0, 1), cB + hstepB, voffB); PG8_STAGE(PG8_SA(0, 0), cA, voffA); PG8_STAGE(PG8_SA(0, 1), cA + hstepA, voffA);
         if (wr == 1) PG8_BAR;
@@ -114,7 +140,8 @@
     }
     for (;;) {
         const bool has_next = S.next(ui + 1, nxt);
-        const char* nA = has_next ? (const char*)g.A + (size_t)nxt.pm * tstepA + PG8_AOFF(nxt) : cA; const char* nB = has_next ? (const char*)g.Bt + (size_t)nxt.pn * tstepB : cB;
+        const char* nA = has_next ? (const char*)g.A + (size_t)nxt.pm * tstepA + PG8_AOFF(nxt) + (size_t)nxt.kt0 * kstep : cA; const char* nB = has_next ? (const char*)g.Bt + (size_t)nxt.pn * tstepB + (size_t)nxt.kt0 * kstep : cB;
+        const int nt = cur.nkt;
         for (int t = 0; t < nt; t += 2) {
             const bool last = (t == nt - 2);
             const char* a1 = cA + (size_t)(t + 1) * kstep;
@@ -130,7 +157,36 @@
             PG8_WAIT_V(8); PG8_WAIT_L(0); PG8_BAR; PG8_MMA(1, 0, At, B0); PG8_MMA(1, 1, At, B1); PG8_BAR; PG8_SCHED;
         }
         if constexpr (ALIGN_EPI) { if (wr == 0) PG8_BAR; }
-        E(acc, cur, wr, wc, fr, fq);
+        if (cur.role == 2) {
+            f32x4* ps = (f32x4*)(pc.part + (size_t)cur.pidx * 65536) + wid * 2048 + lane;
+#pragma unroll
+            for (int a = 0; a < 2; ++a)
+#pragma unroll
+                for (int b = 0; b < 2; ++b)
+#pragma unroll
+                    for (int m = 0; m < 4; ++m)
+#pragma unroll
+                        for (int n = 0; n < 2; ++n) ps[(((a * 2 + b) * 4 + m) * 2 + n) * 64] = acc[a][b][m][n];
+            asm volatile("s_waitcnt vmcnt(0)" ::: "memory"); PG8_BAR;
+            if (tid == 0) { __builtin_amdgcn_fence(__ATOMIC_RELEASE, "agent"); asm volatile("s_waitcnt vmcnt(0)" ::: "memory");
+                __hip_atomic_store(pc.flags + 16 * cur.pidx, pc.epoch, __ATOMIC_RELAXED, __HIP_MEMORY_SCOPE_AGENT); }
+        } else {
+            if (cur.role == 1) {
+                if (wid == 0) { unsigned sp = 0; while (__hip_atomic_load(pc.flags + 16 * cur.pidx, __ATOMIC_RELAXED, __HIP_MEMORY_SCOPE_AGENT) != pc.epoch) { __builtin_amdgcn_s_sleep(2); if (++sp > (1u << 22)) break; }
+                    __builtin_amdgcn_fence(__ATOMIC_ACQUIRE, "agent"); asm volatile("s_waitcnt vmcnt(0)" ::: "memory"); }
+                PG8_BAR; asm volatile("" ::: "memory");
+                const f32x4* ps = (const f32x4*)(pc.part + (size_t)cur.pidx * 65536) + wid * 2048 + lane;
+#pragma unroll
+                for (int a = 0; a < 2; ++a)
+#pragma unroll
+                    for (int b = 0; b < 2; ++b)
+#pragma unroll
+                        for (int m = 0; m < 4; ++m)
+#pragma unroll
+                            for (int n = 0; n < 2; ++n) acc[a][b][m][n] += ps[(((a * 2 + b) * 4 + m) * 2 + n) * 64];
+            }
+            E(acc, cur, wr, wc, fr, fq);
+        }
         if (!has_next) break;
 #pragma unroll
         for (int a = 0; a < 2; ++a)
@@ -185,8 +241,10 @@
 constexpr size_t WS_U = 456 * MiB;
 constexpr size_t WS_SEND = 552 * MiB;
 constexpr size_t WS_LSEG = 560 * MiB;
-constexpr size_t WS_END = 561 * MiB;
+constexpr size_t WS_PART = 562 * MiB;
+constexpr size_t WS_END = 610 * MiB;
 constexpr int CW_BAR = 1024;
+constexpr int CW_PFLAG = 8192;
 
 constexpr int RING_BYTES = 131072, LDSCTL_OFF = RING_BYTES, MISC_OFF = LDSCTL_OFF + 320, LDS_BYTES = 147456;
 constexpr int NWAVES = 8;
@@ -283,7 +341,7 @@
 #pragma unroll
                         for (int n = 0; n < 2; ++n)
 #pragma unroll
-                            for (int e = 0; e < 4; ++e) { const float z = acc[ai][bj][m][n][e], sg = 1.f / (1.f + __expf(-z)), l = lb[n * 4 + e]; o[n][e] = __logf(l + (1.f - l) * sg); }
+                            for (int e = 0; e < 4; ++e) { const float z = acc[ai][bj][m][n][e], sg = __builtin_amdgcn_rcpf(1.f + __expf(-z)), l = lb[n * 4 + e]; o[n][e] = __logf(l + (1.f - l) * sg); }
                         *(f32x4*)dst = o[0]; *(f32x4*)(dst + 4) = o[1];
                     }
             }
@@ -491,10 +549,13 @@
         const int t0 = row0 - s0, c = cb * 256 + lane * 4;
         const float* mp = MOD + (size_t)cvec_of_row(row0) * 2 * NMODC + NMODC;
         const f32x4 gmul = *(const f32x4*)(a.in[10] + 2048 + c) * (*(const f32x4*)(mp + 2048 + c) + 1.f), sh = *(const f32x4*)(mp + c);
-        for (int rr = wave; rr < 80; rr += 8) { const int t = t0 - 8 + rr;
-            if (t >= 0 && t < Tseq) { const int row = s0 + t; const float rstd = rsqrtf(rowss[row] * (1.f / DM) + EPS);
-                const f32x4 x = *(const f32x4*)(XA + (size_t)row * DM + c);
-                *(LAS f32x4*)(T + rr * 256 + lane * 4) = x * rstd * gmul + sh; } }
+        f32x4 xr[10]; float rs[10];
+#pragma unroll
+        for (int i = 0; i < 10; ++i) { const int t = t0 - 8 + wave + 8 * i; const bool ok = t >= 0 && t < Tseq; const int row = s0 + (ok ? t : t0);
+            xr[i] = *(const f32x4*)(XA + (size_t)row * DM + c); rs[i] = rowss[row]; }
+#pragma unroll
+        for (int i = 0; i < 10; ++i) { const int rr = wave + 8 * i; const float rstd = rsqrtf(rs[i] * (1.f / DM) + EPS);
+            *(LAS f32x4*)(T + rr * 256 + lane * 4) = xr[i] * rstd * gmul + sh; }
         __syncthreads();
         switch (g) { case 0: pool_out<1>(T, P, row0, t0, Tseq, cb, tid); break; case 1: pool_out<2>(T, P, row0, t0, Tseq, cb, tid); break;
                      case 2: pool_out<4>(T, P, row0, t0, Tseq, cb, tid); break; default: pool_out<8>(T, P, row0, t0, Tseq, cb, tid); break; }
@@ -521,10 +582,13 @@
 #pragma unroll
         for (int i = 0; i < 4; ++i) { const int j = (e0 + i) & 31; const float inv = exp2f(-(float)j * 0.41524101186092033f); const float ang = pos * inv; cs[i] = __cosf(ang); sn[i] = __sinf(ang); }
     }
+    u32x2 raw6[6];
+#pragma unroll
+    for (int p = 0; p < 6; ++p) raw6[p] = *(const u32x2*)(ZB + (size_t)row * IN_AB + p * 256 + lane * 4);
 #pragma unroll
     for (int p = 0; p < 6; ++p) {
         const int col = p * 256 + lane * 4;
-        const u32x2 raw = *(const u32x2*)(ZB + (size_t)row * IN_AB + col);
+        const u32x2 raw = raw6[p];
         float y[4] = {bflo(raw.x), bfhi(raw.x), bflo(raw.y), bfhi(raw.y)};
         if (p < 5) {
             const float ss = half_sum(y[0] * y[0] + y[1] * y[1] + y[2] * y[2] + y[3] * y[3]);
@@ -620,7 +684,7 @@
 #pragma unroll
         for (int c = 0; c < 4; ++c) {
             const float b = off[c] + cb[jj][c];
-            const float E1 = __expf(fminf(fmaxf(b - bm[c], -80.f), 80.f)), R1 = 1.f / E1;
+            const float E1 = __expf(fminf(fmaxf(b - bm[c], -80.f), 80.f)), R1 = __builtin_amdgcn_rcpf(E1);
             const float kk = 1.f - __expf(R.lf[jj][c]);
             qI[c] = q4[c] * E1; qS[c] = qI[c] * em[c];
             kI[c] = kk * R1; kS_[jj][c] = kI[c] * elm[c];
@@ -713,7 +777,7 @@
     HgRegs RA, RB;
     hg_load(RA, LF, ZB, rowbase, dir, hh, cg, tg, 0);
     hg_load(RB, LF, ZB, rowbase, dir, hh, cg, tg, 1);
-#pragma unroll 1
+#pragma unroll
     for (int ch = 0; ch < 8; ch += 2) {
         hg_chunk(RA, S, ltot, L, OUT, rowbase, dir, hh, ch, cg, tg, r32, hi, e0);
         if (ch + 2 < 8) hg_load(RA, LF, ZB, rowbase, dir, hh, cg, tg, ch + 2);
@@ -771,13 +835,22 @@
     f32x4 run = {0.f, 0.f, 0.f, 0.f}, ltot = {0.f, 0.f, 0.f, 0.f};
     if (dir == 1) ltot = *(const f32x4*)(LSEG + (sbase + seg) * 128 + 4 * cg);
     const f32x4 gn0 = *(const f32x4*)(a.in[16] + e0 + 4 * hi), gn1 = *(const f32x4*)(a.in[16] + e0 + 4 * hi + 8), gn2 = *(const f32x4*)(a.in[16] + e0 + 4 * hi + 16), gn3 = *(const f32x4*)(a.in[16] + e0 + 4 * hi + 24);
+    f32x4 lfn[4]; u32x2 qvn[4];
+#define FX_LOAD(chn) do { _Pragma("unroll") for (int jj = 0; jj < 4; ++jj) { const int row_ = rowbase + 32 * (chn) + 4 * tg + jj; \
+        lfn[jj] = *(const f32x4*)(LF + (size_t)row_ * 2048 + dir * 1024 + hh * 128 + 4 * cg); \
+        qvn[jj] = *(const u32x2*)(ZB + (size_t)row_ * IN_AB + C_HQ + hh * 128 + 4 * cg); } } while (0)
+    FX_LOAD(0);
 #pragma unroll 1
     for (int ch = 0; ch < 8; ++ch) {
         f32x4 lf[4]; u32x2 qv[4];
 #pragma unroll
-        for (int jj = 0; jj < 4; ++jj) { const int row = rowbase + 32 * ch + 4 * tg + jj;
-            lf[jj] = *(const f32x4*)(LF + (size_t)row * 2048 + dir * 1024 + hh * 128 + 4 * cg);
-            qv[jj] = *(const u32x2*)(ZB + (size_t)row * IN_AB + C_HQ + hh * 128 + 4 * cg); }
+        for (int jj = 0; jj < 4; ++jj) { lf[jj] = lfn[jj]; qv[jj] = qvn[jj]; }
+        const int row = rowbase + 32 * ch + r32;
+        f32x4 zin[4]; u32x2 hgraw[4];
+        { const float* ip = OIN + (size_t)row * 1024 + hh * 128 + e0 + 4 * hi; const bf16_t* hgp = ZB + (size_t)row * IN_AB + C_HG + hh * 128 + e0 + 4 * hi;
+#pragma unroll
+          for (int g4 = 0; g4 < 4; ++g4) { zin[g4] = *(const f32x4*)(ip + 8 * g4); hgraw[g4] = *(const u32x2*)(hgp + 8 * g4); } }
+        if (ch + 1 < 8) FX_LOAD(ch + 1);
         f32x4 cb[4]; cb[0] = lf[0]; cb[1] = cb[0] + lf[1]; cb[2] = cb[1] + lf[2]; cb[3] = cb[2] + lf[3];
         *(LAS f32x4*)(L + FX_GT + (tg * 128 + 4 * cg) * 4) = cb[3];
         __syncthreads();
@@ -805,11 +878,9 @@
 #pragma unroll
                 for (int ks = 0; ks < 2; ++ks) { const bf16x8 fq_ = *(const LAS bf16x8*)(L + FX_QS + (r32 * HG_ROW + 32 * db + 16 * ks + 8 * hi) * 2); y = MFMA32(sf[db][ks], fq_, y); }
         }
-        const int row = rowbase + 32 * ch + r32;
-        const float* ip = OIN + (size_t)row * 1024 + hh * 128 + e0 + 4 * hi;
         f32x4 z[4];
 #pragma unroll
-        for (int g4 = 0; g4 < 4; ++g4) z[g4] = *(const f32x4*)(ip + 8 * g4) + (f32x4){y[4 * g4], y[4 * g4 + 1], y[4 * g4 + 2], y[4 * g4 + 3]};
+        for (int g4 = 0; g4 < 4; ++g4) z[g4] = zin[g4] + (f32x4){y[4 * g4], y[4 * g4 + 1], y[4 * g4 + 2], y[4 * g4 + 3]};
         LAS float* Z = (LAS float*)(lds0 + FX_Z);
         if (dir == 1) {
 #pragma unroll
@@ -827,11 +898,10 @@
             const LAS float* red = (const LAS float*)(lds0 + FX_RED);
             const float tot = (red[r32] + red[32 + r32]) + (red[64 + r32] + red[96 + r32]);
             const float rstd = rsqrtf(tot * (1.f / 128.f) + EPS);
-            const bf16_t* hgp = ZB + (size_t)row * IN_AB + C_HG + hh * 128 + e0 + 4 * hi;
             bf16_t* op = A2 + (size_t)row * DM + 1024 + hh * 128 + e0 + 4 * hi;
             const f32x4 gn[4] = {gn0, gn1, gn2, gn3};
 #pragma unroll
-            for (int g4 = 0; g4 < 4; ++g4) { const u32x2 raw = *(const u32x2*)(hgp + 8 * g4);
+            for (int g4 = 0; g4 < 4; ++g4) { const u32x2 raw = hgraw[g4];
                 const f32x4 o = z[g4] * rstd * gn[g4] * (f32x4){bflo(raw.x), bfhi(raw.x), bflo(raw.y), bfhi(raw.y)};
                 u32x2 w; w.x = cvtpk(o.x, o.y); w.y = cvtpk(o.z, o.w); *(u32x2*)(op + 8 * g4) = w; }
         }
@@ -1007,15 +1077,15 @@
     SEAM(0);
     if (IN(1)) norm_rows_bf16(args, nullptr, args.in[10], 0, 0, Hb, gw, NGW, lane);
     SEAM(1);
-    if (IN(2)) { pg8::Gemm g{Hb, W_IN, NTOK, IN_AB, 2048, 2048, 2048, 0, 0}; pg8::StaticOrder S; S.init(NTOK, IN_AB, G, bx);
-        EpiIn E{ZB, LFb, args.in[17]}; pg8::gemm_phase<EpiIn>(lds, g, S, E);
+    if (IN(2)) { pg8::Gemm g{Hb, W_IN, NTOK, IN_AB, 2048, 2048, 2048, 0, 0}; pg8::StaticOrder S; S.init(NTOK, IN_AB, 2048, G, bx);
+        EpiIn E{ZB, LFb, args.in[17]}; pg8::gemm_phase<EpiIn, pg8::StaticOrder>(lds, g, S, E);
         const int f = IDLE_FIRST(624); if (bx >= f) bg_transposes(args, lds, R_OUT, R_M2_0, (bx - f) * NWAVES + wave, (G - f) * NWAVES, wave, lane); }
     SEAM(2);
     if (IN(3)) {
+        for (int row = gw; row < NTOK; row += NGW) post_token(args, row, lane);
+        for (int it = gw; it < 1024; it += NGW) cache_item(args, it, lane);
         if (bx < 192) hgrn_task(args, lds, bx, tid);
-        else { const int w = (bx - 192) * NWAVES + wave, nw = (G - 192) * NWAVES;
-            for (int row = w; row < NTOK; row += nw) post_token(args, row, lane);
-            for (int it = w; it < 1024; it += nw) cache_item(args, it, lane); }
+        else bg_transposes(args, lds, R_M2_0, R_POOL, (bx - 192) * NWAVES + wave, (G - 192) * NWAVES, wave, lane);
     }
     SEAM(3);
     if (IN(4)) {
@@ -1029,32 +1099,32 @@
                 K = (const bf16_t*)(args.ws + WS_KP) + (size_t)(b * 2 + (h >> 2)) * 256 * 128; V = (const bf16_t*)(args.ws + WS_VP) + (size_t)(b * 2 + (h >> 2)) * 256 * 128; seq = 256; }
             att::attn_dense_body(Q, K, V, O, seq, (char*)lds_raw);
         }
-        if (bx >= 192) { for (int t = bx - 192; t < 64; t += G - 192) hgfix_task(args, lds, t, tid);
-            for (int row = (bx - 192) * NWAVES + wave; row < NTOK_P; row += (G - 192) * NWAVES) combine_token(args, row, lane); }
-        else if (bx >= 64) bg_transposes(args, lds, R_M2_0, R_POOL, (bx - 64) * NWAVES + wave, 128 * NWAVES, wave, lane);
+        if (bx >= 192) { for (int t = bx - 192; t < 64; t += G - 192) hgfix_task(args, lds, t, tid); }
+        else if (bx >= 64) { for (int row = (bx - 64) * NWAVES + wave; row < NTOK_P; row += 128 * NWAVES) combine_token(args, row, lane); }
     }
     SEAM(4);
-    if (IN(5)) { pg8::Gemm g{A2, W_OUT, NTOK, DM, 2048, 2048, 2048, 0, 0}; pg8::StaticOrder S; S.init(NTOK, DM, G, bx);
-        EpiRes E{args.in[0], args.in[1], XA, MOD + 2 * 2048, nullptr, Hb, args.in[11], MOD + 4 * 2048, ROWSS}; pg8::gemm_phase<EpiRes>(lds, g, S, E);
+    if (IN(5)) { pg8::Gemm g{A2, W_OUT, NTOK, DM, 2048, 2048, 2048, 0, 0}; pg8::StaticOrder S; S.init(NTOK, DM, 2048, G, bx);
+        EpiRes E{args.in[0], args.in[1], XA, MOD + 2 * 2048, nullptr, Hb, args.in[11], MOD + 4 * 2048, ROWSS}; pg8::gemm_phase<EpiRes, pg8::StaticOrder>(lds, g, S, E);
         const int f = IDLE_FIRST(192); if (bx >= f) for (int wi = 128 + (bx - f); wi < 256; wi += G - f) p0_ada_item(args, lds, wi, tid); }
     SEAM(5);
-    if (IN(6)) { pg8::Gemm g{Hb, W_M1, NTOK, DFF, 2048, 2048, 2048, 0, 0}; pg8::StaticOrder S; S.init(NTOK, DFF, G, bx);
-        EpiRelu2 E{Ub, ROWSS, SW}; pg8::gemm_phase<EpiRelu2>(lds, g, S, E); }
+    if (IN(6)) { pg8::Gemm g{Hb, W_M1, NTOK, DFF, 2048, 2048, 2048, 0, 0}; pg8::StaticOrder S; S.init(NTOK, DFF, 2048, G, bx);
+        EpiRelu2 E{Ub, ROWSS, SW}; pg8::gemm_phase<EpiRelu2, pg8::StaticOrder>(lds, g, S, E); }
     SEAM(6);
-    if (IN(7)) { pg8::Gemm g{Ub, W_M2, NTOK, DM, DFF, DFF, DFF, 0, 0}; pg8::StaticOrder S; S.init(NTOK, DM, G, bx);
-        EpiRes E{XA, XA + (size_t)NTOK_P * DM, XA, MOD + 5 * 2048, nullptr, nullptr, nullptr, nullptr, ROWSS + NTOK}; pg8::gemm_phase<EpiRes>(lds, g, S, E);
+    if (IN(7)) { pg8::Gemm g{Ub, W_M2, NTOK, DM, DFF, DFF, DFF, 0, 0}; pg8::StaticOrder S; S.init(NTOK, DM, DFF, G, bx);
+        EpiRes E{XA, XA + (size_t)NTOK_P * DM, XA, MOD + 5 * 2048, nullptr, nullptr, nullptr, nullptr, ROWSS + NTOK}; pg8::gemm_phase<EpiRes, pg8::StaticOrder>(lds, g, S, E);
         const int f = IDLE_FIRST(192); if (bx >= f) bg_transposes(args, lds, R_POOL, R_END, (bx - f) * NWAVES + wave, (G - f) * NWAVES, wave, lane); }
     SEAM(7);
     if (IN(8)) pool_phase(args, lds, XA, ROWSS + NTOK, Hb, bx, G, tid);
     SEAM(8);
-    if (IN(9)) { pg8::Gemm g{Hb, W_POOL, NTOK, DM, 512, 2048, 512, 1, 512}; pg8::StaticOrder S; S.init(NTOK, DM, G, bx);
-        EpiRes E{XA, XA + (size_t)NTOK_P * DM, XA, MOD + NMODC + 2 * 2048, args.in[19], A2, args.in[11] + 2048, MOD + NMODC + 4 * 2048, ROWSS + 2 * NTOK}; pg8::gemm_phase<EpiRes>(lds, g, S, E); }
+    if (IN(9)) { pg8::Gemm g{Hb, W_POOL, NTOK, DM, 512, 2048, 512, 1, 512}; pg8::StaticOrder S; S.init(NTOK, DM, 512, G, bx);
+        EpiRes E{XA, XA + (size_t)NTOK_P * DM, XA, MOD + NMODC + 2 * 2048, args.in[19], A2, args.in[11] + 2048, MOD + NMODC + 4 * 2048, ROWSS + 2 * NTOK}; pg8::gemm_phase<EpiRes, pg8::StaticOrder>(lds, g, S, E); }
     SEAM(9);
-    if (IN(10)) { pg8::Gemm g{A2, W_M1 + (size_t)DFF * 2048, NTOK, DFF, 2048, 2048, 2048, 0, 0}; pg8::StaticOrder S; S.init(NTOK, DFF, G, bx);
-        EpiRelu2 E{Ub, ROWSS + 2 * NTOK, SW + 3 * DFF}; pg8::gemm_phase<EpiRelu2>(lds, g, S, E); }
+    if (IN(10)) { pg8::Gemm g{A2, W_M1 + (size_t)DFF * 2048, NTOK, DFF, 2048, 2048, 2048, 0, 0}; pg8::StaticOrder S; S.init(NTOK, DFF, 2048, G, bx);
+        EpiRelu2 E{Ub, ROWSS + 2 * NTOK, SW + 3 * DFF}; pg8::gemm_phase<EpiRelu2, pg8::StaticOrder>(lds, g, S, E); }
     SEAM(10);
-    if (IN(11)) { pg8::Gemm g{Ub, W_M2 + (size_t)2048 * DFF, NTOK, DM, DFF, DFF, DFF, 0, 0}; pg8::StaticOrder S; S.init(NTOK, DM, G, bx);
-        EpiRes E{XA, XA + (size_t)NTOK_P * DM, XA, MOD + NMODC + 5 * 2048, nullptr, nullptr, nullptr, nullptr, ROWSS + 3 * NTOK}; pg8::gemm_phase<EpiRes>(lds, g, S, E); }
+    if (IN(11)) { pg8::Gemm g{Ub, W_M2 + (size_t)2048 * DFF, NTOK, DM, DFF, DFF, DFF, 0, 0}; pg8::SplitOrder S; S.init(NTOK, DM, DFF, G, bx);
+        EpiRes E{XA, XA + (size_t)NTOK_P * DM, XA, MOD + NMODC + 5 * 2048, nullptr, nullptr, nullptr, nullptr, ROWSS + 3 * NTOK};
+        pg8::gemm_phase<EpiRes, pg8::SplitOrder>(lds, g, S, E, pg8::PartCtx{(float*)(args.ws + WS_PART), (unsigned*)(args.ws + WS_CTL) + CW_PFLAG, 11u}); }
     SEAM(11);
     if (IN(12)) final_rows(XA, ROWSS + 3 * NTOK, args.in[22], args.out, gw, NGW, lane);
 #undef IN
```

After: 1.267 ms. -4.2%, faster.
